# Kernel optimization log

Hardware: AMD Instinct MI355X
Metric: run time of the kernel (lower is better)

The kernel has to match this reference:

```python
"""Hybrid decoder trunk: interleaved dilated sliding-window attention and chunked spatial-gating MLP.

Layer i uses token mixer (i mod 2): even layers use causal LongNet-style dilated sliding-window
attention with three head groups, (window, dilation) = (128,1), (512,4), (2048,16). Their outputs
are merged per head by softmax-denominator weights. Odd layers use a causal chunked gMLP spatial
gating unit. Each mixer branch is widened Mamba-style: one input projection also yields a SiLU
gate of the branch width that multiplies the branch output before the single output projection.
There is no separate channel mixer. Pre-RMSNorm is applied before every sub-layer, residuals are
plain adds, and one final RMSNorm closes the trunk.

Inputs:  x (BATCH, SEQ, D_MODEL) float32, positions (BATCH, SEQ) int32, per-layer weights.
Output:  (BATCH, SEQ, D_MODEL).
"""
import jax, jax.numpy as jnp
from jax import lax

D_MODEL = 2048
BATCH = 4
SEQ = 2048
DEPTH = 4

N_HEADS = 16
HEAD_DIM = D_MODEL // N_HEADS
MIX_WIDTH = N_HEADS * HEAD_DIM
DIL_GROUPS = ((128, 1), (512, 4), (2048, 16))
N_GROUPS = len(DIL_GROUPS)
ROPE_THETA = 500000.0
ROT_DIM = HEAD_DIM // 4
CHUNK = 128
N_CH_GROUPS = 16
CH_GROUP = MIX_WIDTH // N_CH_GROUPS
RMS_EPS = 1e-6
LN_EPS = 1e-5
NEG_INF = -1e30
N_A = (DEPTH + 1) // 2
N_B = DEPTH // 2
A_IN = N_GROUPS * 3 * MIX_WIDTH + MIX_WIDTH
B_IN = 3 * MIX_WIDTH


def rmsnorm(x, g):
    xf = x.astype(jnp.float32)
    y = xf * lax.rsqrt(jnp.mean(xf * xf, axis=-1, keepdims=True) + RMS_EPS)
    return (y * g.astype(jnp.float32)).astype(x.dtype)


def partial_rope(t, positions):
    half = ROT_DIM // 2
    inv_freq = ROPE_THETA ** (-(jnp.arange(half, dtype=jnp.float32) * 2.0) / ROT_DIM)
    ang = positions.astype(jnp.float32)[..., None] * inv_freq
    cos = jnp.cos(ang)[:, :, None, :]
    sin = jnp.sin(ang)[:, :, None, :]
    tf = t.astype(jnp.float32)
    x1, x2 = tf[..., :half], tf[..., half:ROT_DIM]
    out = jnp.concatenate([x1 * cos - x2 * sin, x2 * cos + x1 * sin, tf[..., ROT_DIM:]], axis=-1)
    return out.astype(t.dtype)


def dilated_window_attention(q, k, v, window, dilation):
    """Causal dilated sliding-window attention.
    Query t attends to keys t - j*dilation, j = 0..window//dilation.
    Keys are gathered by stride: positions are split into `dilation` residue classes, and each
    class runs a banded window of window//dilation steps over 128-aligned blocks
    (current block + previous block).
    q, k, v: (B, S, H, E). Returns out (B, S, H, E) f32 and log-denominator lse (B, S, H) f32.
    """
    b, s, h, e = q.shape
    blk = window // dilation
    span = blk * dilation
    s_pad = -(-s // span) * span
    L = s_pad // dilation
    nb = L // blk
    pad = ((0, 0), (0, s_pad - s), (0, 0), (0, 0))

    def to_blocks(t):
        t = jnp.pad(t.astype(jnp.float32), pad).reshape(b, L, dilation, h, e)
        return t.transpose(0, 2, 1, 3, 4).reshape(b, dilation, nb, blk, h, e)

    def with_prev(t):
        prev = jnp.pad(t, ((0, 0), (0, 0), (1, 0), (0, 0), (0, 0), (0, 0)))[:, :, :-1]
        return jnp.concatenate([prev, t], axis=3)

    qb = to_blocks(q)
    kk = with_prev(to_blocks(k))
    vv = with_prev(to_blocks(v))
    scores = jnp.einsum('brnqhe,brnkhe->brnhqk', qb, kk) * (e ** -0.5)
    qi = jnp.arange(blk)[:, None]
    kj = jnp.arange(2 * blk)[None, :]
    dist = blk + qi - kj
    band = (dist >= 0) & (dist <= blk)
    has_prev = (jnp.arange(nb) > 0)[:, None, None] | (kj >= blk)[None]
    mask = band[None] & has_prev
    scores = jnp.where(mask[:, None], scores, NEG_INF)
    lse = jax.nn.logsumexp(scores, axis=-1)
    p = jnp.exp(scores - lse[..., None])
    out = jnp.einsum('brnhqk,brnkhe->brnqhe', p, vv)
    out = out.reshape(b, dilation, L, h, e).transpose(0, 2, 1, 3, 4).reshape(b, s_pad, h, e)[:, :s]
    lse = lse.transpose(0, 1, 2, 4, 3).reshape(b, dilation, L, h)
    lse = lse.transpose(0, 2, 1, 3).reshape(b, s_pad, h)[:, :s]
    return out, lse


def dilated_attention_layer(x, positions, norm_g, w_in, w_out):
    b, s, _ = x.shape
    hn = rmsnorm(x, norm_g)
    proj = hn @ w_in
    n_qkv = N_GROUPS * 3 * MIX_WIDTH
    qkv = proj[..., :n_qkv].reshape(b, s, N_GROUPS, 3, N_HEADS, HEAD_DIM)
    gate = proj[..., n_qkv:]
    outs, lses = [], []
    for g, (window, dilation) in enumerate(DIL_GROUPS):
        q = partial_rope(qkv[:, :, g, 0], positions)
        k = partial_rope(qkv[:, :, g, 1], positions)
        o, l = dilated_window_attention(q, k, qkv[:, :, g, 2], window, dilation)
        outs.append(o)
        lses.append(l)
    wts = jax.nn.softmax(jnp.stack(lses, axis=0), axis=0)
    mixed = jnp.sum(wts[..., None] * jnp.stack(outs, axis=0), axis=0)
    y = mixed.reshape(b, s, MIX_WIDTH).astype(x.dtype) * jax.nn.silu(gate)
    return x + y @ w_out


def chunked_spatial_gating_layer(x, norm_g, w_in, ln_g, ln_b, w_s, b_s, w_out):
    b, s, _ = x.shape
    hn = rmsnorm(x, norm_g)
    u, v, z = jnp.split(hn @ w_in, 3, axis=-1)
    u = jax.nn.gelu(u, approximate=False)
    v = jax.nn.gelu(v, approximate=False)
    vf = v.astype(jnp.float32)
    mu = jnp.mean(vf, axis=-1, keepdims=True)
    var = jnp.mean(jnp.square(vf - mu), axis=-1, keepdims=True)
    vn = (vf - mu) * lax.rsqrt(var + LN_EPS) * ln_g.astype(jnp.float32) + ln_b.astype(jnp.float32)
    nc = s // CHUNK
    vc = vn.reshape(b, nc, CHUNK, N_CH_GROUPS, CH_GROUP)
    causal = jnp.tril(jnp.ones((CHUNK, CHUNK), dtype=bool))
    wm = jnp.where(causal[None], w_s.astype(jnp.float32), 0.0)
    sv = jnp.einsum('gts,bnsgc->bntgc', wm, vc) + b_s.astype(jnp.float32).T[None, None, :, :, None]
    sgu = u.astype(jnp.float32) * sv.reshape(b, s, MIX_WIDTH)
    y = sgu.astype(x.dtype) * jax.nn.silu(z)
    return x + y @ w_out


def setup_inputs(seed: int = 0) -> dict:
    key = jax.random.key(seed)
    ks = jax.random.split(key, 14)
    f32 = jnp.float32
    x = jax.random.normal(ks[0], (BATCH, SEQ, D_MODEL), f32)
    positions = jnp.broadcast_to(jnp.arange(SEQ, dtype=jnp.int32)[None, :], (BATCH, SEQ))
    a_norm_g = 1.0 + 0.01 * jax.random.normal(ks[1], (N_A, D_MODEL), f32)
    a_w_in = jax.random.normal(ks[2], (N_A, D_MODEL, A_IN), f32) * D_MODEL ** -0.5
    a_w_out = jax.random.normal(ks[3], (N_A, MIX_WIDTH, D_MODEL), f32) * MIX_WIDTH ** -0.5
    b_norm_g = 1.0 + 0.01 * jax.random.normal(ks[4], (N_B, D_MODEL), f32)
    b_w_in = jax.random.normal(ks[5], (N_B, D_MODEL, B_IN), f32) * D_MODEL ** -0.5
    b_ln_g = 1.0 + 0.01 * jax.random.normal(ks[6], (N_B, MIX_WIDTH), f32)
    b_ln_b = 0.01 * jax.random.normal(ks[7], (N_B, MIX_WIDTH), f32)
    b_w_s = jax.random.normal(ks[8], (N_B, N_CH_GROUPS, CHUNK, CHUNK), f32) * CHUNK ** -0.5
    b_b_s = 1.0 + 0.02 * jax.random.normal(ks[9], (N_B, N_CH_GROUPS, CHUNK), f32)
    b_w_out = jax.random.normal(ks[10], (N_B, MIX_WIDTH, D_MODEL), f32) * MIX_WIDTH ** -0.5
    final_norm_g = 1.0 + 0.01 * jax.random.normal(ks[11], (D_MODEL,), f32)
    return {"x": x, "positions": positions,
            "a_norm_g": a_norm_g, "a_w_in": a_w_in, "a_w_out": a_w_out,
            "b_norm_g": b_norm_g, "b_w_in": b_w_in, "b_ln_g": b_ln_g, "b_ln_b": b_ln_b,
            "b_w_s": b_w_s, "b_b_s": b_b_s, "b_w_out": b_w_out,
            "final_norm_g": final_norm_g}


def reference(x, positions, a_norm_g, a_w_in, a_w_out, b_norm_g, b_w_in, b_ln_g, b_ln_b,
              b_w_s, b_b_s, b_w_out, final_norm_g):
    for i in range(DEPTH):
        j = i // 2
        if i % 2 == 0:
            x = dilated_attention_layer(x, positions, a_norm_g[j], a_w_in[j], a_w_out[j])
        else:
            x = chunked_spatial_gating_layer(x, b_norm_g[j], b_w_in[j], b_ln_g[j], b_ln_b[j],
                                             b_w_s[j], b_b_s[j], b_w_out[j])
    return rmsnorm(x, final_norm_g)
```

## Files before the change

kernel.hip:

```cpp
#include <hip/hip_runtime.h>
#include <hip/hip_cooperative_groups.h>
#include <cstdio>
#include <cstdint>
#include <cmath>
namespace cg = cooperative_groups;
#ifndef MK_PER_PHASE
#define MK_PER_PHASE 0
#endif
namespace pg8 {
#define PG8_LAS __attribute__((address_space(3)))
typedef unsigned short bf16_t;
typedef short bf16x8 __attribute__((ext_vector_type(8)));
typedef float f32x4 __attribute__((ext_vector_type(4)));
typedef unsigned u32x4 __attribute__((ext_vector_type(4)));
typedef int i32x4 __attribute__((ext_vector_type(4)));
constexpr int BM = 256, BK = 64, HALF = 128, HTB = HALF * BK * 2  , STAGE_BYTES = 8 * HTB, NXCD = 8, WGM = 8;

__host__ __device__ __forceinline__ int lds_byte(int r, int c) { const int st = (r >> 4) * 2 + (c >> 5), rr = r & 15, cc = c & 31, ob = rr * 64 + cc * 2; return st * 1024 + (ob ^ (((ob >> 9) & 1) << 5)); }
__host__ __device__ __forceinline__ void stage_rc(int b, int& R, int& C) { const int st = b / 1024, sb = b % 1024, swz = sb ^ (((sb >> 9) & 1) << 5); R = (st >> 1) * 16 + swz / 64; C = (st & 1) * 32 + (swz % 64) / 2; }
__host__ __device__ __forceinline__ int perm32(int rho) { const int n = rho >> 4, i = rho & 15; return 8 * (i >> 2) + 4 * n + (i & 3); }

struct Unit { int pm, pn; };
struct Gemm { const bf16_t* A; const bf16_t* Bt; int M, N, K; int bdil; };
__device__ __forceinline__ size_t b_tile_off(const Gemm& g, int pn, int K2) { const int t8 = pn & 7; const int r = (pn >> 3) * 2048 + (g.bdil == 1 ? 256 * t8 : (g.bdil == 4 ? 1024 * (t8 & 1) + (t8 >> 1) : 2 * t8)); return (size_t)r * K2 * 2; }

struct StaticOrder {
    int nM, nN, nwg, G, c;
    __host__ __device__ void init(int M, int N, int G_, int c_) { nM = M / BM; nN = N / BM; nwg = nM * nN; G = G_; c = c_; }
    __host__ __device__ bool next(int i, Unit& u) const {
        const long L = (long)i * G + c; if (L >= nwg) return false;
        int wgid = (int)L; { const int q = nwg / NXCD, r = nwg % NXCD, xcd = wgid % NXCD, off = wgid / NXCD; wgid = (xcd < r ? xcd * (q + 1) : r * (q + 1) + (xcd - r) * q) + off; }
        const int nig = WGM * nN, gid = wgid / nig, fm = gid * WGM, gsz = (nM - fm) < WGM ? (nM - fm) : WGM;
        u.pm = fm + ((wgid % nig) % gsz); u.pn = (wgid % nig) / gsz; return true;
    }
    __device__ __forceinline__ void a_ready(const Unit&) const {}
    __device__ __forceinline__ void done(const Unit&) const {}
};

__device__ __forceinline__ unsigned cvt_pk_bf16(float lo, float hi) { unsigned r; asm volatile("v_cvt_pk_bf16_f32 %0, %1, %2" : "=v"(r) : "v"(lo), "v"(hi)); return r; }
typedef float f32x2 __attribute__((ext_vector_type(2)));
__device__ __forceinline__ f32x2 gelu_pk(f32x2 v) {
    const f32x2 av = __builtin_elementwise_abs(v), d = av * 0.2316418882f + 1.0f;
    f32x2 t; t.x = __builtin_amdgcn_rcpf(d.x); t.y = __builtin_amdgcn_rcpf(d.y);
    f32x2 q = t * 0.5307027145f + (-0.7265760135f); q = q * t + 0.7107068705f; q = q * t + (-0.142248368f); q = q * t + 0.127414796f; q = q * t;
    const f32x2 s = (v * v) * (-0.72134752044f);
    f32x2 e; e.x = __builtin_amdgcn_exp2f(s.x); e.y = __builtin_amdgcn_exp2f(s.y);
    const f32x2 m = v * (q * e), r = v - m;
    f32x2 o; o.x = v.x < 0.f ? m.x : r.x; o.y = v.y < 0.f ? m.y : r.y; return o;
}

constexpr float C2 = 0.08838834764831845f * 1.4426950408889634f;
__device__ __forceinline__ float silu_f(float x) { return x * __builtin_amdgcn_rcpf(1.0f + __builtin_amdgcn_exp2f(-1.4426950408889634f * x)); }
__device__ __forceinline__ u32x4 pack8(const f32x4& v0, const f32x4& v1) { u32x4 w; w.x = cvt_pk_bf16(v0[0], v0[1]); w.y = cvt_pk_bf16(v0[2], v0[3]); w.z = cvt_pk_bf16(v1[0], v1[1]); w.w = cvt_pk_bf16(v1[2], v1[3]); return w; }
__device__ __forceinline__ void gelu8(f32x4& v0, f32x4& v1) { f32x2 a = gelu_pk((f32x2){v0[0], v0[1]}), b = gelu_pk((f32x2){v0[2], v0[3]}), c = gelu_pk((f32x2){v1[0], v1[1]}), d = gelu_pk((f32x2){v1[2], v1[3]});
    v0 = (f32x4){a.x, a.y, b.x, b.y}; v1 = (f32x4){c.x, c.y, d.x, d.y}; }

struct EpiA1 {
    static constexpr bool PERM = true, AFTER_DRAIN = false;
    bf16_t* QK; bf16_t* GATE; const float* COS; const float* SIN; float osc;
    __device__ __forceinline__ void operator()(const f32x4 (&acc)[2][2][4][2], const Unit& u, int wr, int wc, int fr, int fq) const {
        const int pn = u.pn; const int rowb = u.pm * BM + wr * 64 + fr;
        if (pn >= 48) {
            const int col0 = (pn - 48) * 256 + wc * 32 + 8 * fq;
#pragma unroll
            for (int ai = 0; ai < 2; ++ai)
#pragma unroll
                for (int m = 0; m < 4; ++m) { bf16_t* rowp = GATE + (size_t)(rowb + ai * HALF + m * 16) * 2048 + col0;
#pragma unroll
                    for (int bj = 0; bj < 2; ++bj) { f32x4 v0 = acc[ai][bj][m][0] * osc, v1 = acc[ai][bj][m][1] * osc;
#pragma unroll
                        for (int i = 0; i < 4; ++i) { v0[i] = silu_f(v0[i]); v1[i] = silu_f(v1[i]); }
                        *(u32x4*)(rowp + bj * HALF) = pack8(v0, v1); } }
        } else {
            const int g = pn >> 4, qk = (pn >> 3) & 1, hp = pn & 7, dsh = 2 * g, dm1 = (1 << dsh) - 1;
            const float sc = (qk == 0 ? C2 : 1.0f) * osc; const float sgn = fq < 2 ? -1.0f : 1.0f; const int e0 = wc * 32 + 8 * fq;
#pragma unroll
            for (int ai = 0; ai < 2; ++ai)
#pragma unroll
                for (int m = 0; m < 4; ++m) { const int row = rowb + ai * HALF + m * 16, b = row >> 11, s = row & 2047, p = ((s & dm1) << (11 - dsh)) | (s >> dsh);
                    f32x4 c0, c1, s0, s1;
                    if (wc == 0) { const float* cp = COS + (size_t)row * 16 + 8 * (fq & 1); const float* sp = SIN + (size_t)row * 16 + 8 * (fq & 1);
                        c0 = *(const f32x4*)cp; c1 = *(const f32x4*)(cp + 4); s0 = *(const f32x4*)sp; s1 = *(const f32x4*)(sp + 4); }
#pragma unroll
                    for (int bj = 0; bj < 2; ++bj) { f32x4 v0 = acc[ai][bj][m][0], v1 = acc[ai][bj][m][1];
                        if (wc == 0) {
#pragma unroll
                            for (int i = 0; i < 4; ++i) { const float p0 = __shfl_xor(v0[i], 32), p1 = __shfl_xor(v1[i], 32);
                                v0[i] = v0[i] * c0[i] + sgn * p0 * s0[i]; v1[i] = v1[i] * c1[i] + sgn * p1 * s1[i]; } }
                        v0 = v0 * sc; v1 = v1 * sc;
                        bf16_t* dst = QK + ((((size_t)((g * 2 + qk) * 4 + b) * 16 + (2 * hp + bj)) * 2048 + p) * 128 + e0);
                        *(u32x4*)dst = pack8(v0, v1); } }
        }
    }
};
struct EpiB1 {
    static constexpr bool PERM = true, AFTER_DRAIN = false;
    bf16_t* U; bf16_t* ZS;
    __device__ __forceinline__ void operator()(const f32x4 (&acc)[2][2][4][2], const Unit& u, int wr, int wc, int fr, int fq) const {
        const int pn = u.pn; const int rowb = u.pm * BM + wr * 64 + fr; const bool isz = pn >= 8;
        bf16_t* base = isz ? ZS : U; const int col0 = (pn & 7) * 256 + wc * 32 + 8 * fq;
#pragma unroll
        for (int ai = 0; ai < 2; ++ai)
#pragma unroll
            for (int m = 0; m < 4; ++m) { bf16_t* rowp = base + (size_t)(rowb + ai * HALF + m * 16) * 2048 + col0;
#pragma unroll
                for (int bj = 0; bj < 2; ++bj) { f32x4 v0 = acc[ai][bj][m][0], v1 = acc[ai][bj][m][1];
                    if (isz) {
#pragma unroll
                        for (int i = 0; i < 4; ++i) { v0[i] = silu_f(v0[i]); v1[i] = silu_f(v1[i]); }
                    } else gelu8(v0, v1);
                    *(u32x4*)(rowp + bj * HALF) = pack8(v0, v1); } }
    }
};
struct EpiPlain {
    static constexpr bool PERM = true, AFTER_DRAIN = false;
    bf16_t* O; float osc;
    __device__ __forceinline__ void operator()(const f32x4 (&acc)[2][2][4][2], const Unit& u, int wr, int wc, int fr, int fq) const {
        const int rowb = u.pm * BM + wr * 64 + fr; const int col0 = u.pn * BM + wc * 32 + 8 * fq;
#pragma unroll
        for (int ai = 0; ai < 2; ++ai)
#pragma unroll
            for (int m = 0; m < 4; ++m) { bf16_t* rowp = O + (size_t)(col0 >> 5) * 65536 + (size_t)(rowb + ai * HALF + m * 16) * 32 + (col0 & 31);
#pragma unroll
                for (int bj = 0; bj < 2; ++bj) *(u32x4*)(rowp + bj * 4 * 65536) = pack8(acc[ai][bj][m][0] * osc, acc[ai][bj][m][1] * osc); }
    }
};
struct EpiB2 {
    static constexpr bool PERM = true, AFTER_DRAIN = false;
    bf16_t* VT; float* STATS;
    __device__ __forceinline__ void operator()(const f32x4 (&acc)[2][2][4][2], const Unit& u, int wr, int wc, int fr, int fq) const {
        const int rowb = u.pm * BM + wr * 64 + fr; const int col0 = u.pn * BM + wc * 32 + 8 * fq;
        float s1[2][8], s2[2][8];
#pragma unroll
        for (int bj = 0; bj < 2; ++bj)
#pragma unroll
            for (int k = 0; k < 8; ++k) { s1[bj][k] = 0.f; s2[bj][k] = 0.f; }
#pragma unroll
        for (int ai = 0; ai < 2; ++ai)
#pragma unroll
            for (int m = 0; m < 4; ++m) { bf16_t* rowp = VT + (size_t)(col0 >> 5) * 65536 + (size_t)(rowb + ai * HALF + m * 16) * 32 + (col0 & 31);
#pragma unroll
                for (int bj = 0; bj < 2; ++bj) { f32x4 v0 = acc[ai][bj][m][0], v1 = acc[ai][bj][m][1]; gelu8(v0, v1);
#pragma unroll
                    for (int i = 0; i < 4; ++i) { s1[bj][i] += v0[i]; s2[bj][i] += v0[i] * v0[i]; s1[bj][4 + i] += v1[i]; s2[bj][4 + i] += v1[i] * v1[i]; }
                    *(u32x4*)(rowp + bj * 4 * 65536) = pack8(v0, v1); } }
#pragma unroll
        for (int bj = 0; bj < 2; ++bj)
#pragma unroll
            for (int k = 0; k < 8; ++k) {
#pragma unroll
                for (int o = 1; o < 16; o <<= 1) { s1[bj][k] += __shfl_xor(s1[bj][k], o); s2[bj][k] += __shfl_xor(s2[bj][k], o); }
                if (fr == 0) { float* sp = STATS + 2 * (size_t)(col0 + bj * HALF + k); atomicAdd(sp, s1[bj][k]); atomicAdd(sp + 1, s2[bj][k]); } }
    }
};
struct EpiOut {
    static constexpr bool PERM = false, AFTER_DRAIN = false;
    const float* base; float* out;
    __device__ __forceinline__ void operator()(const f32x4 (&acc)[2][2][4][2], const Unit& u, int wr, int wc, int fr, int fq) const {
        const int rowb = u.pm * BM + wr * 64 + fr; const int col0 = u.pn * BM + wc * 32 + 4 * fq;
#pragma unroll
        for (int ai = 0; ai < 2; ++ai)
#pragma unroll
            for (int m = 0; m < 4; ++m) { const size_t off = (size_t)(rowb + ai * HALF + m * 16) * 2048 + col0;
#pragma unroll
                for (int bj = 0; bj < 2; ++bj)
#pragma unroll
                    for (int n = 0; n < 2; ++n) { const f32x4 bs = *(const f32x4*)(base + off + bj * HALF + n * 16); *(f32x4*)(out + off + bj * HALF + n * 16) = bs + acc[ai][bj][m][n]; } }
    }
};
template <class Epi, class Sched, bool ALIGN_EPI = false, bool SP2 = false, bool F8 = false>
__device__ __forceinline__ void gemm_phase(PG8_LAS unsigned char* lds, const Gemm g, const Sched& S, const Epi& E) {
    int tid = threadIdx.x; asm volatile("" : "+v"(tid)); const int wid = __builtin_amdgcn_readfirstlane(tid >> 6), lane = tid & 63, wr = wid >> 2, wc = wid & 3, fr = lane & 15, fq = lane >> 4;
    const int K = F8 ? g.K / 2 : g.K, nt = K / BK;
    unsigned voffA[2], voffB[2];
#pragma unroll
    for (int i = 0; i < 2; ++i) { int R, C; stage_rc(tid * 16 + i * 8192, R, C); const int Rb = Epi::PERM ? ((R & ~31) + perm32(R & 31)) : R;
        voffA[i] = (unsigned)(R * K + C) * 2u; voffB[i] = (unsigned)(Rb * g.bdil * K + C) * 2u; }
    const size_t kstep = (size_t)(BK * 2);
    const size_t hstep = (size_t)HALF * K * 2;
    const size_t tstep = 2 * hstep;
    const size_t hstepB = (g.bdil == 16) ? (size_t)K * 2 : (size_t)HALF * g.bdil * K * 2;
    const unsigned ldsw = (unsigned)wid * 1024u;
    const int aoff = lds_byte(wr * 64 + fr, fq * 8), boff = lds_byte(wc * 32 + fr, fq * 8);
#define PG8_SA(b, h) (((b) * 2 + (h)) * HTB)
#define PG8_SB(b, h) ((4 + (b) * 2 + (h)) * HTB)
#define PG8_STAGE(bufoff, gbase, voff) do { _Pragma("unroll") for (int _i = 0; _i < 2; ++_i) \
        __builtin_amdgcn_global_load_lds((const unsigned*)((const char*)(gbase) + (voff)[_i]), (PG8_LAS unsigned*)(lds + (bufoff) + ldsw + _i * 8192), 16, 0, 0); } while (0)
#define PG8_LDA(dst, b, h) do { _Pragma("unroll") for (int m = 0; m < 4; ++m) _Pragma("unroll") for (int k = 0; k < 2; ++k) dst[m][k] = *(const PG8_LAS bf16x8*)(lds + PG8_SA(b, h) + aoff + m * 2048 + k * 1024); } while (0)
#define PG8_LDB(dst, b, h) do { _Pragma("unroll") for (int n = 0; n < 2; ++n) _Pragma("unroll") for (int k = 0; k < 2; ++k) dst[n][k] = *(const PG8_LAS bf16x8*)(lds + PG8_SB(b, h) + boff + n * 2048 + k * 1024); } while (0)
#define PG8_CAT8(x) __builtin_shufflevector(__builtin_bit_cast(i32x4, (x)[0]), __builtin_bit_cast(i32x4, (x)[1]), 0, 1, 2, 3, 4, 5, 6, 7)
#define PG8_MMA(ai, bj, At, Bt) do { __builtin_amdgcn_s_setprio(1); \
        if constexpr (F8) { _Pragma("unroll") for (int m = 0; m < 4; ++m) _Pragma("unroll") for (int n = 0; n < 2; ++n) \
            asm volatile("v_mfma_f32_16x16x128_f8f6f4 %0, %1, %2, %0" : "+v"(acc[ai][bj][m][n]) : "v"(PG8_CAT8(Bt[n])), "v"(PG8_CAT8(At[m]))); } \
        else { _Pragma("unroll") for (int m = 0; m < 4; ++m) _Pragma("unroll") for (int n = 0; n < 2; ++n) _Pragma("unroll") for (int k = 0; k < 2; ++k) \
            acc[ai][bj][m][n] = __builtin_amdgcn_mfma_f32_16x16x32_bf16(Bt[n][k], At[m][k], acc[ai][bj][m][n], 0, 0, 0); } \
        __builtin_amdgcn_s_setprio(0); } while (0)
#define PG8_WAIT_V(n) asm volatile("s_waitcnt vmcnt(" #n ")" ::: "memory")
#define PG8_WAIT_L(n) asm volatile("s_waitcnt lgkmcnt(" #n ")" ::: "memory")
#define PG8_BAR __builtin_amdgcn_s_barrier()
#define PG8_SCHED __builtin_amdgcn_sched_barrier(0)
    Unit cur, nxt; int ui = 0;
    if (!S.next(0, cur)) return;
    f32x4 acc[2][2][4][2];
#pragma unroll
    for (int a = 0; a < 2; ++a)
#pragma unroll
        for (int b = 0; b < 2; ++b)
#pragma unroll
            for (int m = 0; m < 4; ++m)
#pragma unroll
                for (int n = 0; n < 2; ++n) acc[a][b][m][n] = (f32x4){0.f, 0.f, 0.f, 0.f};
    bf16x8 At[4][2], B0[2][2], B1[2][2];
    const char* cA = (const char*)g.A + (size_t)cur.pm * tstep; const char* cB = (const char*)g.Bt + b_tile_off(g, cur.pn, K);
    S.a_ready(cur);
    if constexpr (SP2) {
        PG8_STAGE(PG8_SB(0, 0), cB, voffB); PG8_STAGE(PG8_SB(0, 1), cB + hstepB, voffB); PG8_STAGE(PG8_SA(0, 0), cA, voffA); PG8_STAGE(PG8_SA(0, 1), cA + hstep, voffA);
        if (wr == 1) PG8_BAR;
        PG8_WAIT_V(2); PG8_BAR;
        PG8_STAGE(PG8_SB(1, 0), cB + kstep, voffB); PG8_STAGE(PG8_SA(1, 0), cA + kstep, voffA); PG8_STAGE(PG8_SB(1, 1), cB + hstepB + kstep, voffB);
        PG8_WAIT_V(6); PG8_BAR;
    } else {
        PG8_STAGE(PG8_SB(0, 0), cB, voffB); PG8_STAGE(PG8_SA(0, 0), cA, voffA); PG8_STAGE(PG8_SB(0, 1), cB + hstepB, voffB); PG8_STAGE(PG8_SA(0, 1), cA + hstep, voffA);
        if (wr == 1) PG8_BAR;
        PG8_WAIT_V(4); PG8_BAR;
        PG8_STAGE(PG8_SB(1, 0), cB + kstep, voffB); PG8_STAGE(PG8_SA(1, 0), cA + kstep, voffA); PG8_STAGE(PG8_SB(1, 1), cB + hstepB + kstep, voffB);
        PG8_WAIT_V(6); PG8_BAR;
    }
    for (;;) {
        const bool has_next = S.next(ui + 1, nxt);
        const char* nA = has_next ? (const char*)g.A + (size_t)nxt.pm * tstep : cA; const char* nB = has_next ? (const char*)g.Bt + b_tile_off(g, nxt.pn, K) : cB;
        for (int t = 0; t < nt; t += 2) {
            const bool last = (t == nt - 2);
            const char* a1 = cA + (size_t)(t + 1) * kstep;
            const char* a2 = last ? nA : cA + (size_t)(t + 2) * kstep; const char* b2 = last ? nB : cB + (size_t)(t + 2) * kstep;
            const char* a3 = a2 + kstep; const char* b3 = b2 + kstep;
            if (last && has_next) S.a_ready(nxt);
            if constexpr (SP2) {
            PG8_LDB(B0, 0, 0); PG8_LDB(B1, 0, 1); PG8_SCHED; PG8_LDA(At, 0, 0); PG8_STAGE(PG8_SA(1, 1), a1 + hstep, voffA);
            PG8_WAIT_V(8); PG8_WAIT_L(0); PG8_BAR; PG8_MMA(0, 0, At, B0); PG8_MMA(0, 1, At, B1); PG8_BAR; PG8_SCHED;
            PG8_LDA(At, 0, 1); PG8_STAGE(PG8_SB(0, 0), b2, voffB); PG8_STAGE(PG8_SB(0, 1), b2 + hstepB, voffB); PG8_STAGE(PG8_SA(0, 0), a2, voffA);
            PG8_WAIT_V(8); PG8_WAIT_L(0); PG8_BAR; PG8_MMA(1, 0, At, B0); PG8_MMA(1, 1, At, B1); PG8_BAR; PG8_SCHED;
            PG8_LDB(B0, 1, 0); PG8_LDB(B1, 1, 1); PG8_SCHED; PG8_LDA(At, 1, 0); PG8_STAGE(PG8_SA(0, 1), a2 + hstep, voffA);
            PG8_WAIT_V(8); PG8_WAIT_L(0); PG8_BAR; PG8_MMA(0, 0, At, B0); PG8_MMA(0, 1, At, B1); PG8_BAR; PG8_SCHED;
            PG8_LDA(At, 1, 1); PG8_STAGE(PG8_SB(1, 0), b3, voffB); PG8_STAGE(PG8_SB(1, 1), b3 + hstepB, voffB); PG8_STAGE(PG8_SA(1, 0), a3, voffA);
            PG8_WAIT_V(8); PG8_WAIT_L(0); PG8_BAR; PG8_MMA(1, 0, At, B0); PG8_MMA(1, 1, At, B1); PG8_BAR; PG8_SCHED;
            } else {
            PG8_LDB(B0, 0, 0); PG8_SCHED; PG8_LDA(At, 0, 0); PG8_STAGE(PG8_SA(1, 1), a1 + hstep, voffA);
            PG8_WAIT_L(8); PG8_BAR; PG8_WAIT_L(0); PG8_MMA(0, 0, At, B0); PG8_BAR; PG8_SCHED;
            PG8_LDB(B1, 0, 1); PG8_STAGE(PG8_SB(0, 0), b2, voffB);
            PG8_BAR; PG8_WAIT_L(0); PG8_MMA(0, 1, At, B1); PG8_BAR;
            PG8_LDA(At, 0, 1); PG8_STAGE(PG8_SA(0, 0), a2, voffA);
            PG8_BAR; PG8_WAIT_L(0); PG8_MMA(1, 0, At, B0); PG8_BAR; PG8_SCHED;
            PG8_STAGE(PG8_SB(0, 1), b2 + hstepB, voffB);
            PG8_WAIT_V(6); PG8_BAR; PG8_MMA(1, 1, At, B1); PG8_BAR;
            PG8_LDB(B0, 1, 0); PG8_SCHED; PG8_LDA(At, 1, 0); PG8_STAGE(PG8_SA(0, 1), a2 + hstep, voffA);
            PG8_WAIT_L(8); PG8_BAR; PG8_WAIT_L(0); PG8_MMA(0, 0, At, B0); PG8_BAR; PG8_SCHED;
            PG8_LDB(B1, 1, 1); PG8_STAGE(PG8_SB(1, 0), b3, voffB);
            PG8_BAR; PG8_WAIT_L(0); PG8_MMA(0, 1, At, B1); PG8_BAR;
            PG8_LDA(At, 1, 1); PG8_STAGE(PG8_SA(1, 0), a3, voffA);
            PG8_BAR; PG8_WAIT_L(0); PG8_MMA(1, 0, At, B0); PG8_BAR; PG8_SCHED;
            PG8_STAGE(PG8_SB(1, 1), b3 + hstepB, voffB);
            PG8_WAIT_V(6); PG8_BAR; PG8_MMA(1, 1, At, B1); PG8_BAR;
            }
        }
        if constexpr (F8) asm volatile("s_nop 15\n\ts_nop 15" ::: "memory");
        if constexpr (ALIGN_EPI) { if (wr == 0) PG8_BAR; }
        if constexpr (!Epi::AFTER_DRAIN) { E(acc, cur, wr, wc, fr, fq); S.done(cur); }
        if (!has_next) break;
#pragma unroll
        for (int a = 0; a < 2; ++a)
#pragma unroll
            for (int b = 0; b < 2; ++b)
#pragma unroll
                for (int m = 0; m < 4; ++m)
#pragma unroll
                    for (int n = 0; n < 2; ++n) acc[a][b][m][n] = (f32x4){0.f, 0.f, 0.f, 0.f};
        cur = nxt; cA = nA; cB = nB; ++ui;
        if constexpr (ALIGN_EPI) { if (wr == 1) PG8_BAR; }
    }
    PG8_WAIT_V(0);
    if constexpr (!ALIGN_EPI) { if (wr == 0) PG8_BAR; }
    PG8_BAR;
    if constexpr (Epi::AFTER_DRAIN) { E.fused(acc, cur, wr, wc, fr, fq, lds, wid, lane); S.done(cur); }
#undef PG8_SA
#undef PG8_SB
#undef PG8_STAGE
#undef PG8_LDA
#undef PG8_LDB
#undef PG8_MMA
#undef PG8_CAT8
#undef PG8_WAIT_V
#undef PG8_WAIT_L
#undef PG8_BAR
#undef PG8_SCHED
}
}

constexpr int NWAVES = 8, NTHR = NWAVES * 64;
constexpr int BATCH = 4, SEQ = 2048, DM = 2048, MTOK = BATCH * SEQ;
constexpr int A_IN = 20480, B_IN = 6144, NA1 = 14336;
constexpr float RMS_EPS = 1e-6f, LN_EPS = 1e-5f;
constexpr size_t MiB = 1u << 20;
constexpr size_t SZ_ACT = (size_t)MTOK * DM * 2;
constexpr size_t WS_WAIN = 2 * MiB;
constexpr size_t WS_WAOUT = WS_WAIN + 2 * (size_t)A_IN * DM * 2;
constexpr size_t WS_WBIN = WS_WAOUT + 2 * (size_t)DM * DM * 2;
constexpr size_t WS_WBOUT = WS_WBIN + 2 * (size_t)B_IN * DM * 2;
constexpr size_t WS_WM = WS_WBOUT + 2 * (size_t)DM * DM * 2;
constexpr size_t WS_COS = WS_WM + 2 * 16 * 128 * 128 * 2;
constexpr size_t WS_SIN = WS_COS + (size_t)MTOK * 16 * 4;
constexpr size_t WS_STATS = WS_SIN + (size_t)MTOK * 16 * 4;
constexpr size_t WS_LSE = WS_STATS + 2 * (size_t)MTOK * 2 * 4;
constexpr size_t WS_X = WS_LSE + 3 * (size_t)MTOK * 16 * 4;
constexpr size_t WS_XN = WS_X + 2 * SZ_ACT;
constexpr size_t WS_QK = WS_XN + SZ_ACT;
constexpr size_t WS_VT = WS_QK + 6 * SZ_ACT;
constexpr size_t WS_GATE = WS_VT + 3 * SZ_ACT;
constexpr size_t WS_OG = WS_GATE + SZ_ACT;
constexpr size_t WS_Y = WS_OG + 3 * SZ_ACT;
constexpr size_t WS_END = WS_Y + SZ_ACT;
constexpr size_t WS_BAR = 65536;
constexpr int LDS_BYTES = 147456;

typedef unsigned short bf16;
typedef unsigned v4u __attribute__((ext_vector_type(4)));
typedef unsigned v2u __attribute__((ext_vector_type(2)));
typedef float f32x4 __attribute__((ext_vector_type(4)));
typedef float f32x2v __attribute__((ext_vector_type(2)));
typedef float f32x16 __attribute__((ext_vector_type(16)));
typedef short bf16x8 __attribute__((ext_vector_type(8)));
typedef __bf16 bf16x2_t __attribute__((ext_vector_type(2)));
#define LAS __attribute__((address_space(3)))
#define MFMA32(a, b, c) __builtin_amdgcn_mfma_f32_32x32x16_bf16((a), (b), (c), 0, 0, 0)
__device__ __forceinline__ unsigned pk2(float lo, float hi) { f32x2v v = {lo, hi}; bf16x2_t b = __builtin_convertvector(v, bf16x2_t); return __builtin_bit_cast(unsigned, b); }
__device__ __forceinline__ float bflo(unsigned w) { return __builtin_bit_cast(float, w << 16); }
__device__ __forceinline__ float bfhi(unsigned w) { return __builtin_bit_cast(float, w & 0xffff0000u); }
__device__ __forceinline__ float wave_sum(float v) {
#pragma unroll
    for (int o = 1; o < 64; o <<= 1) v += __shfl_xor(v, o);
    return v;
}

#define XB_TMO      128
#define XB_XCNT(j)  (256  + 64 * (j))
#define XB_XSUB(j)  (1280 + 64 * (j))
#define XB_XGEN(j)  (2304 + 64 * (j))
#define XB_TOP      3328
#define XB_TOPGEN   3392
#define XCD_BAR_WORDS 3456
#define XB_SPIN_CAP (1u << 18)

__device__ __forceinline__ unsigned xb_ld(unsigned* p)              { return __hip_atomic_load(p, __ATOMIC_RELAXED, __HIP_MEMORY_SCOPE_AGENT); }
__device__ __forceinline__ unsigned xb_add(unsigned* p, unsigned v) { return __hip_atomic_fetch_add(p, v, __ATOMIC_RELAXED, __HIP_MEMORY_SCOPE_AGENT); }
__device__ __forceinline__ unsigned xb_xcc_id() { return (unsigned)__builtin_amdgcn_s_getreg((3 << 11) | 20) & 0xFu; }
#define XB_SPIN(cond, bar) do { unsigned _sp = 0; while (cond) { __builtin_amdgcn_s_sleep(1); \
    if ((++_sp & 255u) == 0u) { if (xb_ld(&(bar)[XB_TMO])) break; if (_sp > XB_SPIN_CAP) { atomicAdd(&(bar)[XB_TMO], 1u); break; } } } } while (0)

struct XcdBarrier {
    unsigned* bar; unsigned x;
    volatile LAS unsigned* st;
};

__device__ __forceinline__ XcdBarrier xcd_barrier_post(unsigned* bar, volatile LAS unsigned* st) {
    XcdBarrier b; b.bar = bar; b.x = xb_xcc_id(); b.st = st;
    if (threadIdx.x == 0) (void)xb_add(&bar[XB_XCNT(b.x)], 1u);
    return b;
}
__device__ __forceinline__ void xcd_barrier_complete(unsigned* bar, unsigned x, unsigned& nloc, unsigned& nx) {
    const unsigned G = gridDim.x * gridDim.y * gridDim.z;
    unsigned sum, cnt, mine, sp = 0u;
    for (;;) {
        sum = 0u; cnt = 0u; mine = 0u;
#pragma unroll
        for (unsigned j = 0; j < 16; ++j) { const unsigned c = xb_ld(&bar[XB_XCNT(j)]); sum += c; cnt += (c > 0u) ? 1u : 0u; mine = (j == x) ? c : mine; }
        if (sum == G) break;
        __builtin_amdgcn_s_sleep(1);
        if ((++sp & 255u) == 0u) { if (xb_ld(&bar[XB_TMO])) break; if (sp > XB_SPIN_CAP) { atomicAdd(&bar[XB_TMO], 1u); break; } }
    }
    nloc = mine > 0u ? mine : 1u; nx = cnt > 0u ? cnt : 1u;
}

__device__ __forceinline__ void xcd_barrier(const XcdBarrier& b) {
    asm volatile("s_waitcnt vmcnt(0)" ::: "memory");
    __syncthreads();
    if (threadIdx.x == 0) {
        unsigned* bar = b.bar;
        __builtin_amdgcn_s_waitcnt(0);
        unsigned nloc = b.st[0], nx = b.st[1];
        if (nloc == 0u) { xcd_barrier_complete(bar, b.x, nloc, nx); b.st[0] = nloc; b.st[1] = nx; }
        const unsigned old = xb_add(&bar[XB_XSUB(b.x)], 1u);
        const unsigned gen = old / nloc;
        if (old + 1u == (gen + 1u) * nloc) {
            __builtin_amdgcn_fence(__ATOMIC_RELEASE, "agent");
            asm volatile("s_waitcnt vmcnt(0)" ::: "memory");
            const unsigned og = xb_add(&bar[XB_TOP], 1u);
            const unsigned tg = og / nx;
            if (og + 1u == (tg + 1u) * nx) xb_add(&bar[XB_TOPGEN], 1u);
            else XB_SPIN(xb_ld(&bar[XB_TOPGEN]) == tg, bar);
            __builtin_amdgcn_fence(__ATOMIC_ACQUIRE, "agent");
            xb_add(&bar[XB_XGEN(b.x)], 1u);
            asm volatile("s_waitcnt vmcnt(0)" ::: "memory");
        } else {
            XB_SPIN(xb_ld(&bar[XB_XGEN(b.x)]) == gen, bar);
            __builtin_amdgcn_fence(__ATOMIC_ACQUIRE, "agent");
            asm volatile("s_waitcnt vmcnt(0)" ::: "memory");
        }
    }
    __syncthreads();
}

__device__ __forceinline__ int launder(int v) { asm volatile("" : "+v"(v)); return v; }
struct Args {
    const float* x; const int* pos; const float* a_norm_g; const float* a_w_in; const float* a_w_out; const float* b_norm_g; const float* b_w_in;
    const float* b_ln_g; const float* b_ln_b; const float* b_w_s; const float* b_b_s; const float* b_w_out; const float* final_g;
    float* out; unsigned char* ws; double invf[16];
    int ph_lo, ph_hi;
};

__device__ __forceinline__ void p0_transpose_item(const float* W, int K, int N, bf16* WT, int row_off, LAS float* scr, int kb, int nb, int lane) {
    const int k0 = 64 * kb, n0 = 32 * nb;
#pragma unroll 8
    for (int i = 0; i < 32; ++i) { const int kk = 2 * i + (lane >> 5); scr[kk * 33 + (lane & 31)] = W[(size_t)(k0 + kk) * N + n0 + (lane & 31)]; }
    asm volatile("s_waitcnt lgkmcnt(0)" ::: "memory");
    const int c = lane & 7;
#pragma unroll
    for (int j = 0; j < 4; ++j) { const int n = (lane >> 3) + 8 * j; const LAS float* s = scr + (8 * c) * 33 + n;
        v4u o; o.x = pk2(s[0 * 33], s[1 * 33]); o.y = pk2(s[2 * 33], s[3 * 33]); o.z = pk2(s[4 * 33], s[5 * 33]); o.w = pk2(s[6 * 33], s[7 * 33]);
        *(v4u*)(WT + (size_t)(row_off + n0 + n) * K + k0 + 8 * c) = o; }
    asm volatile("s_waitcnt lgkmcnt(0)" ::: "memory");
}
constexpr float W8_SCALE = 32.0f;
__device__ __forceinline__ unsigned pk4_fp8(float a, float b, float c, float d) {
    a = fminf(fmaxf(a, -448.f), 448.f); b = fminf(fmaxf(b, -448.f), 448.f); c = fminf(fmaxf(c, -448.f), 448.f); d = fminf(fmaxf(d, -448.f), 448.f);
    int w = 0; w = __builtin_amdgcn_cvt_pk_fp8_f32(a, b, w, false); w = __builtin_amdgcn_cvt_pk_fp8_f32(c, d, w, true); return (unsigned)w; }
__device__ __forceinline__ void p0_transpose_item_f8(const float* W, int K, int N, unsigned char* WT, int row_off, LAS float* scr, int kb, int nb, int lane) {
    const int k0 = 64 * kb, n0 = 32 * nb;
#pragma unroll 8
    for (int i = 0; i < 32; ++i) { const int kk = 2 * i + (lane >> 5); scr[kk * 33 + (lane & 31)] = W[(size_t)(k0 + kk) * N + n0 + (lane & 31)] * W8_SCALE; }
    asm volatile("s_waitcnt lgkmcnt(0)" ::: "memory");
    const int c = lane & 7;
#pragma unroll
    for (int j = 0; j < 4; ++j) { const int n = (lane >> 3) + 8 * j; const LAS float* s = scr + (8 * c) * 33 + n;
        v2u o; o.x = pk4_fp8(s[0 * 33], s[1 * 33], s[2 * 33], s[3 * 33]); o.y = pk4_fp8(s[4 * 33], s[5 * 33], s[6 * 33], s[7 * 33]);
        *(v2u*)(WT + (size_t)(row_off + n0 + n) * K + k0 + 8 * c) = o; }
    asm volatile("s_waitcnt lgkmcnt(0)" ::: "memory");
}
template <int MODE  > __device__ __forceinline__ void rms_row(const float* xrow, const float* g, void* orow, int lane) {
    const f32x4* xr = (const f32x4*)xrow + lane; const f32x4* gr = (const f32x4*)g + lane;
    f32x4 v[8]; float s = 0.f;
#pragma unroll
    for (int j = 0; j < 8; ++j) { v[j] = xr[64 * j]; s += (v[j].x * v[j].x + v[j].y * v[j].y) + (v[j].z * v[j].z + v[j].w * v[j].w); }
    const float rstd = 1.0f / sqrtf(wave_sum(s) * (1.0f / DM) + RMS_EPS);
#pragma unroll
    for (int j = 0; j < 8; ++j) { const f32x4 gg = gr[64 * j]; const f32x4 y = v[j] * rstd * gg;
        if (MODE == 1) ((f32x4*)orow + lane)[64 * j] = y;
        else if (MODE == 2) ((unsigned*)orow + lane)[64 * j] = pk4_fp8(y.x, y.y, y.z, y.w);
        else { v2u w; w.x = pk2(y.x, y.y); w.y = pk2(y.z, y.w); ((v2u*)orow + lane)[64 * j] = w; } }
}

struct AttnUnit { unsigned uq, uk, uv; int p0, t0; unsigned orow; };
__device__ __forceinline__ AttnUnit attn_decode(int wu) {
    AttnUnit u; const int g = wu >> 12, rest = wu & 4095, qw = rest & 3, blk = (rest >> 2) & 15, h = (rest >> 6) & 15, b = rest >> 10;
    const int dsh = 2 * g; const bool has_prev = (blk & ((16 >> dsh) - 1)) != 0;
    u.uq = __builtin_amdgcn_readfirstlane((unsigned)((((g * 2 + 0) * 4 + b) * 16 + h) * 2048 + blk * 128 + qw * 32) * 256u);
    u.uk = __builtin_amdgcn_readfirstlane((unsigned)((((g * 2 + 1) * 4 + b) * 16 + h) * 2048) * 256u);
    u.uv = __builtin_amdgcn_readfirstlane((unsigned)(g * 2048 * 8192 + b * 64 * 65536 + h * 128 * 32) * 2u);
    u.p0 = __builtin_amdgcn_readfirstlane(blk * 128 - 128 + qw * 32); u.t0 = __builtin_amdgcn_readfirstlane(has_prev ? 0 : 4 - qw);
    u.orow = __builtin_amdgcn_readfirstlane((unsigned)(((g * 4 + b) * 16 + h) * 2048 + blk * 128 + qw * 32));
    return u;
}
__device__ __forceinline__ void attn_phase(const bf16* QK, const bf16* VT, bf16* OG, float* LSE, int gw, int NGW, int lane, LAS unsigned char* wl) {
    const int q = lane & 31, hh = lane >> 5;
    const int kperm = (q & 0x13) | ((q & 4) << 1) | ((q & 8) >> 1);
    const unsigned lq = (unsigned)(q * 128 + 8 * hh) * 2u, lk = (unsigned)(kperm * 128 + 8 * hh) * 2u, lv = (unsigned)(q * 32 + 8 * hh) * 2u;
    const char* QKc = (const char*)QK; const char* VTc = (const char*)VT;
    LAS bf16x8* qs = (LAS bf16x8*)(wl + lane * 16);
    bf16x8 kf[8], vf[4][2], vn[4][2];
#define ATT_LDKV(U, P, VD) do { const char* kp_ = QKc + ((U).uk + (unsigned)(P) * 256u + lk); const char* vp_ = VTc + ((U).uv + (unsigned)((P) >> 5) * 131072u + lv); \
        _Pragma("unroll") for (int c = 0; c < 8; ++c) kf[c] = *(const bf16x8*)(kp_ + 32 * c); \
        _Pragma("unroll") for (int db = 0; db < 4; ++db) { VD[db][0] = *(const bf16x8*)(vp_ + db * 2048); VD[db][1] = *(const bf16x8*)(vp_ + db * 2048 + 32); } } while (0)
    for (int wu = gw; wu < 3 * 4096; wu += NGW) {
        const AttnUnit u = attn_decode(wu);
        { const char* qp_ = QKc + (u.uq + lq);
#pragma unroll
          for (int c = 0; c < 8; ++c) qs[c * 64] = *(const bf16x8*)(qp_ + 32 * c); }
        ATT_LDKV(u, u.p0 + 32 * u.t0, vf);
        f32x16 O[4];
#pragma unroll
        for (int db = 0; db < 4; ++db)
#pragma unroll
            for (int i = 0; i < 16; ++i) O[db][i] = 0.f;
        float m = -INFINITY, l = 0.f;
        for (int t = u.t0; t < 5; ++t) {
            const int p0 = u.p0 + 32 * t;
            f32x16 S;
#pragma unroll
            for (int i = 0; i < 16; ++i) S[i] = 0.f;
#pragma unroll
            for (int c = 0; c < 8; ++c) { const bf16x8 qv = qs[c * 64]; S = MFMA32(kf[c], qv, S); }
            __builtin_amdgcn_sched_barrier(0);
            if (t < 4) { ATT_LDKV(u, p0 + 32, vn); }
            __builtin_amdgcn_sched_barrier(0);
            if (t == 0) {
#pragma unroll
                for (int i = 0; i < 16; ++i) { const int kt = 16 * (i >> 3) + 8 * hh + (i & 7); if (kt < q) S[i] = -INFINITY; }
            }
            if (t == 4) {
#pragma unroll
                for (int i = 0; i < 16; ++i) { const int kt = 16 * (i >> 3) + 8 * hh + (i & 7); if (kt > q) S[i] = -INFINITY; }
            }
            float mx = S[0];
#pragma unroll
            for (int i = 1; i < 16; ++i) mx = fmaxf(mx, S[i]);
            mx = fmaxf(mx, __shfl_xor(mx, 32));
            const float mn = fmaxf(m, mx), alpha = __builtin_amdgcn_exp2f(m - mn);
            float rs = 0.f;
#pragma unroll
            for (int i = 0; i < 16; ++i) { S[i] = __builtin_amdgcn_exp2f(S[i] - mn); rs += S[i]; }
            l = l * alpha + rs; m = mn;
#pragma unroll
            for (int db = 0; db < 4; ++db)
#pragma unroll
                for (int i = 0; i < 16; ++i) O[db][i] *= alpha;
            v4u w0, w1;
            w0.x = pk2(S[0], S[1]); w0.y = pk2(S[2], S[3]); w0.z = pk2(S[4], S[5]); w0.w = pk2(S[6], S[7]);
            w1.x = pk2(S[8], S[9]); w1.y = pk2(S[10], S[11]); w1.z = pk2(S[12], S[13]); w1.w = pk2(S[14], S[15]);
            const bf16x8 ps0 = __builtin_bit_cast(bf16x8, w0), ps1 = __builtin_bit_cast(bf16x8, w1);
#pragma unroll
            for (int db = 0; db < 4; ++db) { O[db] = MFMA32(vf[db][0], ps0, O[db]); O[db] = MFMA32(vf[db][1], ps1, O[db]); }
            __builtin_amdgcn_sched_barrier(0);
            if (t < 4) {
#pragma unroll
                for (int db = 0; db < 4; ++db) { vf[db][0] = vn[db][0]; vf[db][1] = vn[db][1]; } }
        }
        l += __shfl_xor(l, 32);
        const float inv = 1.0f / l, lse2 = m + __builtin_amdgcn_logf(l);
        bf16* op = OG + (size_t)(u.orow + q) * 128 + 4 * hh;
#pragma unroll
        for (int db = 0; db < 4; ++db)
#pragma unroll
            for (int i4 = 0; i4 < 4; ++i4) { v2u w; w.x = pk2(O[db][4 * i4] * inv, O[db][4 * i4 + 1] * inv); w.y = pk2(O[db][4 * i4 + 2] * inv, O[db][4 * i4 + 3] * inv);
                *(v2u*)(op + db * 32 + 8 * i4) = w; }
        if (hh == 0) LSE[u.orow + q] = lse2;
    }
#undef ATT_LDKV
}
__device__ __forceinline__ void merge_phase(const bf16* OG, const float* LSE, const bf16* GATE, bf16* Y, int gw, int NGW, int lane) {
    for (int row = gw; row < MTOK; row += NGW) { const int b = row >> 11, s = row & 2047;
#pragma unroll
        for (int j = 0; j < 4; ++j) { const int col = lane * 8 + 512 * j, h = col >> 7, e = col & 127;
            size_t r[3]; float lg[3];
#pragma unroll
            for (int g = 0; g < 3; ++g) { const int dsh = 2 * g, p = ((s & ((1 << dsh) - 1)) << (11 - dsh)) | (s >> dsh); r[g] = ((size_t)(g * 4 + b) * 16 + h) * 2048 + p; lg[g] = LSE[r[g]]; }
            const float mx = fmaxf(lg[0], fmaxf(lg[1], lg[2]));
            float w0 = __builtin_amdgcn_exp2f(lg[0] - mx), w1 = __builtin_amdgcn_exp2f(lg[1] - mx), w2 = __builtin_amdgcn_exp2f(lg[2] - mx);
            const float inv = 1.0f / (w0 + w1 + w2); w0 *= inv; w1 *= inv; w2 *= inv;
            const v4u a = *(const v4u*)(OG + r[0] * 128 + e), bb = *(const v4u*)(OG + r[1] * 128 + e), c = *(const v4u*)(OG + r[2] * 128 + e), gt = *(const v4u*)(GATE + (size_t)row * 2048 + col);
            v4u o;
#pragma unroll
            for (int k = 0; k < 4; ++k) {
                const float ylo = (w0 * bflo(a[k]) + w1 * bflo(bb[k]) + w2 * bflo(c[k])) * bflo(gt[k]);
                const float yhi = (w0 * bfhi(a[k]) + w1 * bfhi(bb[k]) + w2 * bfhi(c[k])) * bfhi(gt[k]);
                o[k] = pk2(ylo, yhi); }
            *(v4u*)(Y + (size_t)row * 2048 + col) = o; }
    }
}
__device__ __forceinline__ void sgu_phase(const bf16* VTB, const float* STATS, const float* LNG, const float* LNB, const bf16* WM, const float* BS, const bf16* U, const bf16* ZS, bf16* Y,
                                          int gw, int NGW, int lane) {
    const int r = lane & 31, hh = lane >> 5;
    for (int wu = gw; wu < 4096; wu += NGW) {
        const int cblk = wu & 3, g = (wu >> 2) & 15, chunk = (wu >> 6) & 15, b = wu >> 10;
        const int ch = g * 128 + cblk * 32 + r, tok0 = b * 2048 + chunk * 128;
        const float lng = LNG[ch], lnb = LNB[ch];
        bf16x8 af[8];
#pragma unroll
        for (int ks = 0; ks < 8; ++ks) { const int s0 = 16 * ks + 8 * hh;
            const v4u raw = *(const v4u*)(VTB + (size_t)((tok0 + 16 * ks) >> 5) * 65536 + (size_t)ch * 32 + ((16 * ks) & 31) + 8 * hh);
            const f32x4* st = (const f32x4*)(STATS + 2 * (size_t)(tok0 + s0));
            v4u o;
#pragma unroll
            for (int k = 0; k < 4; ++k) { const f32x4 sv = st[k];
                const float mu0 = sv.x * (1.0f / 2048), mu1 = sv.z * (1.0f / 2048);
                const float a0 = lng / sqrtf(fmaxf(sv.y * (1.0f / 2048) - mu0 * mu0, 0.f) + LN_EPS), a1 = lng / sqrtf(fmaxf(sv.w * (1.0f / 2048) - mu1 * mu1, 0.f) + LN_EPS);
                o[k] = pk2(bflo(raw[k]) * a0 + (lnb - mu0 * a0), bfhi(raw[k]) * a1 + (lnb - mu1 * a1)); }
            af[ks] = __builtin_bit_cast(bf16x8, o); }
#pragma unroll
        for (int tb = 0; tb < 4; ++tb) {
            f32x16 D;
#pragma unroll
            for (int i = 0; i < 16; ++i) D[i] = 0.f;
            const bf16* wp = WM + (size_t)(g * 128 + tb * 32 + r) * 128 + 8 * hh;
#pragma unroll
            for (int ks = 0; ks < 2 * tb + 2; ++ks) { const bf16x8 bfr = *(const bf16x8*)(wp + 16 * ks); D = MFMA32(af[ks], bfr, D); }
            const int t = tb * 32 + r; const float bs = BS[g * 128 + t];
            const size_t rowoff = (size_t)(tok0 + t) * 2048 + g * 128 + cblk * 32 + 4 * hh;
#pragma unroll
            for (int i4 = 0; i4 < 4; ++i4) { const v2u uu = *(const v2u*)(U + rowoff + 8 * i4), zz = *(const v2u*)(ZS + rowoff + 8 * i4);
                v2u w; w.x = pk2(bflo(uu.x) * (D[4 * i4] + bs) * bflo(zz.x), bfhi(uu.x) * (D[4 * i4 + 1] + bs) * bfhi(zz.x));
                w.y = pk2(bflo(uu.y) * (D[4 * i4 + 2] + bs) * bflo(zz.y), bfhi(uu.y) * (D[4 * i4 + 3] + bs) * bfhi(zz.y));
                *(v2u*)(Y + rowoff + 8 * i4) = w; }
        }
    }
}

constexpr int N_PHASES = 19;
__global__ void __launch_bounds__(NTHR) trunk_fwd(Args args) {
    extern __shared__ __attribute__((aligned(16))) unsigned char lds[];
    const int tid = threadIdx.x, lane = tid & 63, wave = __builtin_amdgcn_readfirstlane(tid >> 6);
    const int G = gridDim.x, bx = blockIdx.x;
    const int gw = bx * NWAVES + wave, NGW = G * NWAVES;
    unsigned char* ws = args.ws;
    bf16* WAin = (bf16*)(ws + WS_WAIN); bf16* WAout = (bf16*)(ws + WS_WAOUT); bf16* WBin = (bf16*)(ws + WS_WBIN); bf16* WBout = (bf16*)(ws + WS_WBOUT); bf16* WM = (bf16*)(ws + WS_WM);
    float* COS = (float*)(ws + WS_COS); float* SIN = (float*)(ws + WS_SIN); float* STATS = (float*)(ws + WS_STATS); float* LSE = (float*)(ws + WS_LSE);
    float* X = (float*)(ws + WS_X); bf16* XN = (bf16*)(ws + WS_XN); bf16* QK = (bf16*)(ws + WS_QK); bf16* VT = (bf16*)(ws + WS_VT); bf16* GATE = (bf16*)(ws + WS_GATE);
    bf16* OG = (bf16*)(ws + WS_OG); bf16* Y = (bf16*)(ws + WS_Y);
    bf16* U = OG; bf16* ZS = OG + (size_t)MTOK * 2048;
    const int lo = args.ph_lo, hi = args.ph_hi;
#define IN(k) (lo <= (k) && (k) < hi)
    volatile LAS unsigned* MISC = (volatile LAS unsigned*)((LAS unsigned char*)lds + 131072 + 320);
    if (tid < 32) MISC[tid] = 0u;
    unsigned* barw = (unsigned*)(ws + WS_BAR);
#if !MK_PER_PHASE
    if (bx == 0) for (int i = tid; i < XCD_BAR_WORDS; i += NTHR) __hip_atomic_store(barw + i, 0u, __ATOMIC_RELAXED, __HIP_MEMORY_SCOPE_AGENT);
#endif
    __syncthreads();
    XcdBarrier xbar; xbar.bar = barw; xbar.x = 0; xbar.st = MISC + 8;
#if MK_PER_PHASE
#define SEAM(k) do { } while (0)
#else
#define SEAM(k) do { if (IN(k) && IN((k) + 1)) xcd_barrier(xbar); } while (0)
#endif
    if (IN(0)) {
        LAS float* scr = (LAS float*)((LAS unsigned char*)lds + wave * 16384);
        constexpr int I_AIN = 32 * (A_IN / 32), I_SQ = 32 * (DM / 32), I_BIN = 32 * (B_IN / 32);
        constexpr int NITEMS = 2 * (I_AIN + I_SQ + I_BIN + I_SQ);
        for (int it = gw; it < NITEMS; it += NGW) {
            int r = it; const int j = r / (NITEMS / 2); r -= j * (NITEMS / 2);
            if (r < I_AIN) { const int nblk = A_IN / 32, kb = r / nblk, nb = r % nblk, sb = (nb * 32) / 2048;
                const int db = sb == 9 ? 6 : ((sb % 3) == 2 ? 7 + sb / 3 : 2 * (sb / 3) + (sb % 3));
                p0_transpose_item_f8(args.a_w_in + (size_t)j * DM * A_IN, DM, A_IN, (unsigned char*)WAin + (size_t)j * A_IN * DM, (db - sb) * 2048, scr, kb, nb, lane); continue; } r -= I_AIN;
            if (r < I_SQ) { p0_transpose_item(args.a_w_out + (size_t)j * DM * DM, DM, DM, WAout + (size_t)j * DM * DM, 0, scr, r / (DM / 32), r % (DM / 32), lane); continue; } r -= I_SQ;
            if (r < I_BIN) { const int nblk = B_IN / 32, kb = r / nblk, nb = r % nblk, sb = (nb * 32) / 2048;
                const int db = sb == 0 ? 0 : (sb == 1 ? 2 : 1);
                p0_transpose_item(args.b_w_in + (size_t)j * DM * B_IN, DM, B_IN, WBin + (size_t)j * B_IN * DM, (db - sb) * 2048, scr, kb, nb, lane); continue; } r -= I_BIN;
            p0_transpose_item(args.b_w_out + (size_t)j * DM * DM, DM, DM, WBout + (size_t)j * DM * DM, 0, scr, r / (DM / 32), r % (DM / 32), lane);
        }
        const int gt = bx * NTHR + tid, NGT = G * NTHR;
        for (int i = gt; i < 2 * 16 * 128 * 128 / 2; i += NGT) { const int e = 2 * i, s = e & 127, t = (e >> 7) & 127;
            const f32x2v w = *(const f32x2v*)(args.b_w_s + e); ((unsigned*)WM)[i] = pk2(s <= t ? w.x : 0.f, s + 1 <= t ? w.y : 0.f); }
        for (int i = gt; i < MTOK * 16; i += NGT) { const int tok = i >> 4, f = i & 15; const double rev = (double)args.pos[tok] * args.invf[f]; const float fr = (float)(rev - floor(rev));
            COS[i] = __builtin_amdgcn_cosf(fr); SIN[i] = __builtin_amdgcn_sinf(fr); }
        for (int i = gt; i < 2 * MTOK * 2; i += NGT) STATS[i] = 0.f;
        for (int m = gw; m < MTOK; m += NGW) rms_row<2>(args.x + (size_t)m * DM, args.a_norm_g, (unsigned char*)XN + (size_t)m * DM, lane);
    }
#if !MK_PER_PHASE
    cg::this_grid().sync();
    xbar = xcd_barrier_post(barw, MISC + 8);
#endif
    for (int rep = 0; rep < 2; ++rep) {
        const int P = 1 + 9 * rep;
        if (IN(P)) {
            const unsigned char* W = (const unsigned char*)WAin + (size_t)rep * A_IN * DM;
            { pg8::Gemm g{XN, (const bf16*)W, MTOK, NA1, DM, 1}; pg8::StaticOrder S; S.init(MTOK, NA1, G, bx); pg8::EpiA1 E{QK, GATE, COS, SIN, 1.0f / W8_SCALE};
              pg8::gemm_phase<pg8::EpiA1, pg8::StaticOrder, true, true, true>((LAS unsigned char*)lds, g, S, E); }
            for (int grp = 0; grp < 3; ++grp) {
                pg8::Gemm g{(const bf16*)(W + (size_t)(NA1 + grp * 2048) * DM), XN, 2048, MTOK, DM, 1 << (2 * grp)}; pg8::StaticOrder S; S.init(2048, MTOK, G, bx);
                pg8::EpiPlain E{VT + (size_t)grp * 2048 * 8192, 1.0f / W8_SCALE};
                pg8::gemm_phase<pg8::EpiPlain, pg8::StaticOrder, true, true, true>((LAS unsigned char*)lds, g, S, E); }
        }
        SEAM(P);
        if (IN(P + 1)) attn_phase(QK, VT, OG, LSE, gw, NGW, launder(lane), (LAS unsigned char*)lds + wave * 16384);
        SEAM(P + 1);
        if (IN(P + 2)) merge_phase(OG, LSE, GATE, Y, gw, NGW, launder(lane));
        SEAM(P + 2);
        if (IN(P + 3)) { pg8::Gemm g{Y, WAout + (size_t)rep * DM * DM, MTOK, DM, DM, 1}; pg8::StaticOrder S; S.init(MTOK, DM, G, bx); pg8::EpiOut E{rep == 0 ? args.x : X, X};
            pg8::gemm_phase<pg8::EpiOut, pg8::StaticOrder, true, true>((LAS unsigned char*)lds, g, S, E); }
        SEAM(P + 3);
        if (IN(P + 4)) { const int ln = launder(lane); const float* gn = args.b_norm_g + (size_t)rep * DM; for (int m = gw; m < MTOK; m += NGW) rms_row<0>(X + (size_t)m * DM, gn, XN + (size_t)m * DM, ln); }
        SEAM(P + 4);
        if (IN(P + 5)) {
            const bf16* W = WBin + (size_t)rep * B_IN * DM;
            { pg8::Gemm g{XN, W, MTOK, 4096, DM, 1}; pg8::StaticOrder S; S.init(MTOK, 4096, G, bx); pg8::EpiB1 E{U, ZS};
              pg8::gemm_phase<pg8::EpiB1, pg8::StaticOrder, true, true>((LAS unsigned char*)lds, g, S, E); }
            { pg8::Gemm g{W + (size_t)4096 * DM, XN, 2048, MTOK, DM, 1}; pg8::StaticOrder S; S.init(2048, MTOK, G, bx); pg8::EpiB2 E{VT, STATS + (size_t)rep * MTOK * 2};
              pg8::gemm_phase<pg8::EpiB2, pg8::StaticOrder, true, true>((LAS unsigned char*)lds, g, S, E); }
        }
        SEAM(P + 5);
        if (IN(P + 6)) sgu_phase(VT, STATS + (size_t)rep * MTOK * 2, args.b_ln_g + (size_t)rep * DM, args.b_ln_b + (size_t)rep * DM, WM + (size_t)rep * 16 * 128 * 128, args.b_b_s + (size_t)rep * 16 * 128, U, ZS, Y, gw, NGW, launder(lane));
        SEAM(P + 6);
        if (IN(P + 7)) { pg8::Gemm g{Y, WBout + (size_t)rep * DM * DM, MTOK, DM, DM, 1}; pg8::StaticOrder S; S.init(MTOK, DM, G, bx); pg8::EpiOut E{X, X};
            pg8::gemm_phase<pg8::EpiOut, pg8::StaticOrder, true, true>((LAS unsigned char*)lds, g, S, E); }
        SEAM(P + 7);
        if (IN(P + 8)) { const int ln = launder(lane);
            if (rep == 0) { const float* gn = args.a_norm_g + DM; for (int m = gw; m < MTOK; m += NGW) rms_row<2>(X + (size_t)m * DM, gn, (unsigned char*)XN + (size_t)m * DM, ln); }
            else { for (int m = gw; m < MTOK; m += NGW) rms_row<1>(X + (size_t)m * DM, args.final_g, args.out + (size_t)m * DM, ln); }
        }
        if (rep == 0) SEAM(P + 8);
    }
#undef IN
#undef SEAM
}

extern "C" void kernel_launch(void* const* d_in, const int* in_sizes, int n_in, void* d_out, int out_size, void* d_ws, size_t ws_size, hipStream_t stream) {
    static int grid = 0;
    if (grid == 0) {
        if (n_in != 13 || in_sizes[0] != MTOK * DM || out_size != MTOK * DM || ws_size < WS_END) { fprintf(stderr, "kernel_launch: unexpected shapes / workspace (n_in %d, in0 %d, out %d, ws %zu, need %zu)\n", n_in, n_in > 0 ? in_sizes[0] : -1, out_size, ws_size, (size_t)WS_END); grid = -1; return; }
        int dev = 0, cus = 0, per_cu = 0;
        if (hipGetDevice(&dev) != hipSuccess || hipDeviceGetAttribute(&cus, hipDeviceAttributeMultiprocessorCount, dev) != hipSuccess) { grid = -1; return; }
        if (hipFuncSetAttribute((const void*)trunk_fwd, hipFuncAttributeMaxDynamicSharedMemorySize, LDS_BYTES) != hipSuccess) { fprintf(stderr, "kernel_launch: hipFuncSetAttribute failed\n"); grid = -1; return; }
        if (hipOccupancyMaxActiveBlocksPerMultiprocessor(&per_cu, (const void*)trunk_fwd, NTHR, LDS_BYTES) != hipSuccess || per_cu < 1) { fprintf(stderr, "kernel_launch: occupancy query failed (%d)\n", per_cu); (void)hipGetLastError(); grid = -1; return; }
        grid = cus * per_cu;
    }
    if (grid < 0) return;
    Args a{};
    a.x = (const float*)d_in[0]; a.pos = (const int*)d_in[1]; a.a_norm_g = (const float*)d_in[2]; a.a_w_in = (const float*)d_in[3]; a.a_w_out = (const float*)d_in[4];
    a.b_norm_g = (const float*)d_in[5]; a.b_w_in = (const float*)d_in[6]; a.b_ln_g = (const float*)d_in[7]; a.b_ln_b = (const float*)d_in[8]; a.b_w_s = (const float*)d_in[9];
    a.b_b_s = (const float*)d_in[10]; a.b_w_out = (const float*)d_in[11]; a.final_g = (const float*)d_in[12];
    a.out = (float*)d_out; a.ws = (unsigned char*)d_ws;
    for (int i = 0; i < 16; ++i) a.invf[i] = pow(500000.0, -(double)i / 16.0) / 6.283185307179586476925;
#if MK_PER_PHASE
    for (int p = 0; p < N_PHASES; ++p) { a.ph_lo = p; a.ph_hi = p + 1; hipLaunchKernelGGL(trunk_fwd, dim3(grid), dim3(NTHR), LDS_BYTES, stream, a); }
#else
    a.ph_lo = 0; a.ph_hi = N_PHASES;
    void* kargs[] = {&a};
    const hipError_t e = hipLaunchCooperativeKernel((const void*)trunk_fwd, dim3(grid), dim3(NTHR), kargs, LDS_BYTES, stream);
    if (e != hipSuccess) fprintf(stderr, "kernel_launch: cooperative launch failed: %s (grid %d)\n", hipGetErrorString(e), grid);
#endif
}
```

Before: 2.176 ms.

## Fuse RMSNorm into GEMM epilogues, merge GEMMs into multi-problem phases, use FP8 Q/K/V

```diff
diff --git a/kernel.hip b/kernel.hip
--- a/kernel.hip
+++ b/kernel.hip
@@ -4,9 +4,16 @@
 #include <cstdint>
 #include <cmath>
 namespace cg = cooperative_groups;
+#ifndef A_VG_FP8
+#define A_VG_FP8 1
+#endif
+#ifndef A_GATE_BF16
+#define A_GATE_BF16 1
+#endif
 #ifndef MK_PER_PHASE
 #define MK_PER_PHASE 0
 #endif
+__device__ __forceinline__ int lane_id() { int l; asm volatile("v_mbcnt_lo_u32_b32 %0, -1, 0\n\tv_mbcnt_hi_u32_b32 %0, -1, %0" : "=v"(l)); return l; }
 namespace pg8 {
 #define PG8_LAS __attribute__((address_space(3)))
 typedef unsigned short bf16_t;
@@ -20,10 +27,8 @@
 __host__ __device__ __forceinline__ void stage_rc(int b, int& R, int& C) { const int st = b / 1024, sb = b % 1024, swz = sb ^ (((sb >> 9) & 1) << 5); R = (st >> 1) * 16 + swz / 64; C = (st & 1) * 32 + (swz % 64) / 2; }
 __host__ __device__ __forceinline__ int perm32(int rho) { const int n = rho >> 4, i = rho & 15; return 8 * (i >> 2) + 4 * n + (i & 3); }
 
-struct Unit { int pm, pn; };
-struct Gemm { const bf16_t* A; const bf16_t* Bt; int M, N, K; int bdil; };
-__device__ __forceinline__ size_t b_tile_off(const Gemm& g, int pn, int K2) { const int t8 = pn & 7; const int r = (pn >> 3) * 2048 + (g.bdil == 1 ? 256 * t8 : (g.bdil == 4 ? 1024 * (t8 & 1) + (t8 >> 1) : 2 * t8)); return (size_t)r * K2 * 2; }
-
+struct Unit { int pm, pn, k; };
+struct Prob { const char* A; const char* B; int nM, nN, bdil; };
 struct StaticOrder {
     int nM, nN, nwg, G, c;
     __host__ __device__ void init(int M, int N, int G_, int c_) { nM = M / BM; nN = N / BM; nwg = nM * nN; G = G_; c = c_; }
@@ -36,6 +41,31 @@
     __device__ __forceinline__ void a_ready(const Unit&) const {}
     __device__ __forceinline__ void done(const Unit&) const {}
 };
+struct MultiOrder {
+    Prob p0, p1, p2, p3; int np, G, c, rowbytes;
+    __device__ __forceinline__ static void map(const Prob& P, int wgid, Unit& u) {
+        const int nM = P.nM, nN = P.nN, nwg = nM * nN;
+        { const int q = nwg / NXCD, r = nwg % NXCD, xcd = wgid % NXCD, off = wgid / NXCD; wgid = (xcd < r ? xcd * (q + 1) : r * (q + 1) + (xcd - r) * q) + off; }
+        const int nig = WGM * nN, gid = wgid / nig, fm = gid * WGM, gsz = (nM - fm) < WGM ? (nM - fm) : WGM;
+        u.pm = fm + ((wgid % nig) % gsz); u.pn = (wgid % nig) / gsz;
+    }
+    __device__ __forceinline__ bool next(int i, Unit& u) const {
+        long L = (long)i * G + c;
+        { const int n = p0.nM * p0.nN; if (L < n) { map(p0, (int)L, u); u.k = 0; return true; } L -= n; }
+        if (np > 1) { const int n = p1.nM * p1.nN; if (L < n) { map(p1, (int)L, u); u.k = 1; return true; } L -= n; }
+        if (np > 2) { const int n = p2.nM * p2.nN; if (L < n) { map(p2, (int)L, u); u.k = 2; return true; } L -= n; }
+        if (np > 3) { const int n = p3.nM * p3.nN; if (L < n) { map(p3, (int)L, u); u.k = 3; return true; } L -= n; }
+        return false;
+    }
+    __device__ __forceinline__ const char* selA(int k) const { return k == 0 ? p0.A : (k == 1 ? p1.A : (k == 2 ? p2.A : p3.A)); }
+    __device__ __forceinline__ const char* selB(int k) const { return k == 0 ? p0.B : (k == 1 ? p1.B : (k == 2 ? p2.B : p3.B)); }
+    __device__ __forceinline__ int bdil(const Unit& u) const { return u.k == 0 ? p0.bdil : (u.k == 1 ? p1.bdil : (u.k == 2 ? p2.bdil : p3.bdil)); }
+    __device__ __forceinline__ const char* a_base(const Unit& u) const { return selA(u.k) + (size_t)u.pm * 256 * rowbytes; }
+    __device__ __forceinline__ const char* b_base(const Unit& u) const { const int d = bdil(u), t8 = u.pn & 7; const int r = (u.pn >> 3) * 2048 + (d == 1 ? 256 * t8 : (d == 4 ? 1024 * (t8 & 1) + (t8 >> 1) : 2 * t8)); return selB(u.k) + (size_t)r * rowbytes; }
+    __device__ __forceinline__ void a_ready(const Unit&) const {}
+    __device__ __forceinline__ void done(const Unit&) const {}
+};
+
 
 __device__ __forceinline__ unsigned cvt_pk_bf16(float lo, float hi) { unsigned r; asm volatile("v_cvt_pk_bf16_f32 %0, %1, %2" : "=v"(r) : "v"(lo), "v"(hi)); return r; }
 typedef float f32x2 __attribute__((ext_vector_type(2)));
@@ -57,54 +87,57 @@
 
 struct EpiA1 {
     static constexpr bool PERM = true, AFTER_DRAIN = false;
-    bf16_t* QK; bf16_t* GATE; const float* COS; const float* SIN; float osc;
+    bf16_t* QK; bf16_t* GATE; const float* COS; const float* SIN; float osc; int pn0; const float* rss;
     __device__ __forceinline__ void operator()(const f32x4 (&acc)[2][2][4][2], const Unit& u, int wr, int wc, int fr, int fq) const {
-        const int pn = u.pn; const int rowb = u.pm * BM + wr * 64 + fr;
+        const int pn = u.pn + pn0; const int rowb = u.pm * BM + wr * 64 + fr;
         if (pn >= 48) {
             const int col0 = (pn - 48) * 256 + wc * 32 + 8 * fq;
 #pragma unroll
             for (int ai = 0; ai < 2; ++ai)
 #pragma unroll
-                for (int m = 0; m < 4; ++m) { bf16_t* rowp = GATE + (size_t)(rowb + ai * HALF + m * 16) * 2048 + col0;
-#pragma unroll
-                    for (int bj = 0; bj < 2; ++bj) { f32x4 v0 = acc[ai][bj][m][0] * osc, v1 = acc[ai][bj][m][1] * osc;
+                for (int m = 0; m < 4; ++m) { bf16_t* rowp = GATE + (size_t)(rowb + ai * HALF + m * 16) * 2048 + col0; const float rs = osc * __builtin_amdgcn_rsqf(rss[rowb + ai * HALF + m * 16] * (1.0f / 2048) + 1e-6f);
+#pragma unroll
+                    for (int bj = 0; bj < 2; ++bj) { f32x4 v0 = acc[ai][bj][m][0] * rs, v1 = acc[ai][bj][m][1] * rs;
 #pragma unroll
                         for (int i = 0; i < 4; ++i) { v0[i] = silu_f(v0[i]); v1[i] = silu_f(v1[i]); }
                         *(u32x4*)(rowp + bj * HALF) = pack8(v0, v1); } }
         } else {
             const int g = pn >> 4, qk = (pn >> 3) & 1, hp = pn & 7, dsh = 2 * g, dm1 = (1 << dsh) - 1;
-            const float sc = (qk == 0 ? C2 : 1.0f) * osc; const float sgn = fq < 2 ? -1.0f : 1.0f; const int e0 = wc * 32 + 8 * fq;
+            const float sc = osc; const float sgn = fq < 2 ? -1.0f : 1.0f; const int e0 = wc * 32 + 8 * fq;
 #pragma unroll
             for (int ai = 0; ai < 2; ++ai)
 #pragma unroll
                 for (int m = 0; m < 4; ++m) { const int row = rowb + ai * HALF + m * 16, b = row >> 11, s = row & 2047, p = ((s & dm1) << (11 - dsh)) | (s >> dsh);
-                    f32x4 c0, c1, s0, s1;
+                    f32x4 c0, c1, s0, s1; const float scr = sc * __builtin_amdgcn_rsqf(rss[row] * (1.0f / 2048) + 1e-6f);
                     if (wc == 0) { const float* cp = COS + (size_t)row * 16 + 8 * (fq & 1); const float* sp = SIN + (size_t)row * 16 + 8 * (fq & 1);
-                        c0 = *(const f32x4*)cp; c1 = *(const f32x4*)(cp + 4); s0 = *(const f32x4*)sp; s1 = *(const f32x4*)(sp + 4); }
+                        c0 = *(const f32x4*)cp; c1 = *(const f32x4*)(cp + 4); s0 = *(const f32x4*)sp; s1 = *(const f32x4*)(sp + 4);
+                        }
 #pragma unroll
                     for (int bj = 0; bj < 2; ++bj) { f32x4 v0 = acc[ai][bj][m][0], v1 = acc[ai][bj][m][1];
                         if (wc == 0) {
 #pragma unroll
                             for (int i = 0; i < 4; ++i) { const float p0 = __shfl_xor(v0[i], 32), p1 = __shfl_xor(v1[i], 32);
                                 v0[i] = v0[i] * c0[i] + sgn * p0 * s0[i]; v1[i] = v1[i] * c1[i] + sgn * p1 * s1[i]; } }
-                        v0 = v0 * sc; v1 = v1 * sc;
-                        bf16_t* dst = QK + ((((size_t)((g * 2 + qk) * 4 + b) * 16 + (2 * hp + bj)) * 2048 + p) * 128 + e0);
-                        *(u32x4*)dst = pack8(v0, v1); } }
+                        v0 = v0 * scr; v1 = v1 * scr;
+                        unsigned char* dst = (unsigned char*)QK + ((((size_t)((g * 2 + qk) * 4 + b) * 16 + (2 * hp + bj)) * 2048 + p) * 128 + e0);
+                        int w0 = 0, w1 = 0; w0 = __builtin_amdgcn_cvt_pk_fp8_f32(v0[0], v0[1], w0, false); w0 = __builtin_amdgcn_cvt_pk_fp8_f32(v0[2], v0[3], w0, true);
+                        w1 = __builtin_amdgcn_cvt_pk_fp8_f32(v1[0], v1[1], w1, false); w1 = __builtin_amdgcn_cvt_pk_fp8_f32(v1[2], v1[3], w1, true);
+                        *(unsigned long long*)dst = ((unsigned long long)(unsigned)w1 << 32) | (unsigned)w0; } }
         }
     }
 };
 struct EpiB1 {
     static constexpr bool PERM = true, AFTER_DRAIN = false;
-    bf16_t* U; bf16_t* ZS;
+    bf16_t* U; bf16_t* ZS; const float* rss;
     __device__ __forceinline__ void operator()(const f32x4 (&acc)[2][2][4][2], const Unit& u, int wr, int wc, int fr, int fq) const {
         const int pn = u.pn; const int rowb = u.pm * BM + wr * 64 + fr; const bool isz = pn >= 8;
         bf16_t* base = isz ? ZS : U; const int col0 = (pn & 7) * 256 + wc * 32 + 8 * fq;
 #pragma unroll
         for (int ai = 0; ai < 2; ++ai)
 #pragma unroll
-            for (int m = 0; m < 4; ++m) { bf16_t* rowp = base + (size_t)(rowb + ai * HALF + m * 16) * 2048 + col0;
-#pragma unroll
-                for (int bj = 0; bj < 2; ++bj) { f32x4 v0 = acc[ai][bj][m][0], v1 = acc[ai][bj][m][1];
+            for (int m = 0; m < 4; ++m) { bf16_t* rowp = base + (size_t)(rowb + ai * HALF + m * 16) * 2048 + col0; const float rs = __builtin_amdgcn_rsqf(rss[rowb + ai * HALF + m * 16] * (1.0f / 2048) + 1e-6f);
+#pragma unroll
+                for (int bj = 0; bj < 2; ++bj) { f32x4 v0 = acc[ai][bj][m][0] * rs, v1 = acc[ai][bj][m][1] * rs;
                     if (isz) {
 #pragma unroll
                         for (int i = 0; i < 4; ++i) { v0[i] = silu_f(v0[i]); v1[i] = silu_f(v1[i]); }
@@ -114,72 +147,106 @@
 };
 struct EpiPlain {
     static constexpr bool PERM = true, AFTER_DRAIN = false;
-    bf16_t* O; float osc;
+    bf16_t* O; float osc; const float* rss; int dsh;
     __device__ __forceinline__ void operator()(const f32x4 (&acc)[2][2][4][2], const Unit& u, int wr, int wc, int fr, int fq) const {
         const int rowb = u.pm * BM + wr * 64 + fr; const int col0 = u.pn * BM + wc * 32 + 8 * fq;
 #pragma unroll
-        for (int ai = 0; ai < 2; ++ai)
-#pragma unroll
-            for (int m = 0; m < 4; ++m) { bf16_t* rowp = O + (size_t)(col0 >> 5) * 65536 + (size_t)(rowb + ai * HALF + m * 16) * 32 + (col0 & 31);
-#pragma unroll
-                for (int bj = 0; bj < 2; ++bj) *(u32x4*)(rowp + bj * 4 * 65536) = pack8(acc[ai][bj][m][0] * osc, acc[ai][bj][m][1] * osc); }
+        for (int bj = 0; bj < 2; ++bj) { const int c = col0 + bj * HALF, p = c & 2047, Lm1 = (2048 >> dsh) - 1; const float* rp = rss + (c & ~2047) + ((p & Lm1) << dsh) + (p >> (11 - dsh));
+            f32x4 r0, r1;
+#pragma unroll
+            for (int k = 0; k < 4; ++k) { r0[k] = osc * __builtin_amdgcn_rsqf(rp[k << dsh] * (1.0f / 2048) + 1e-6f); r1[k] = osc * __builtin_amdgcn_rsqf(rp[(k + 4) << dsh] * (1.0f / 2048) + 1e-6f); }
+#pragma unroll
+            for (int ai = 0; ai < 2; ++ai)
+#pragma unroll
+                for (int m = 0; m < 4; ++m) { bf16_t* rowp = O + (size_t)((c >> 5)) * 65536 + (size_t)(rowb + ai * HALF + m * 16) * 32 + (c & 31);
+                    *(u32x4*)rowp = pack8(acc[ai][bj][m][0] * r0, acc[ai][bj][m][1] * r1); } }
     }
 };
 struct EpiB2 {
     static constexpr bool PERM = true, AFTER_DRAIN = false;
-    bf16_t* VT; float* STATS;
+    bf16_t* VT; float* STATS; const float* rss;
+    __device__ __forceinline__ static float row16_sum(float v) {
+        v += __builtin_bit_cast(float, __builtin_amdgcn_update_dpp(0, __builtin_bit_cast(int, v), 0xB1, 0xf, 0xf, true));
+        v += __builtin_bit_cast(float, __builtin_amdgcn_update_dpp(0, __builtin_bit_cast(int, v), 0x4E, 0xf, 0xf, true));
+        v += __builtin_bit_cast(float, __builtin_amdgcn_update_dpp(0, __builtin_bit_cast(int, v), 0x141, 0xf, 0xf, true));
+        v += __builtin_bit_cast(float, __builtin_amdgcn_update_dpp(0, __builtin_bit_cast(int, v), 0x140, 0xf, 0xf, true));
+        return v; }
     __device__ __forceinline__ void operator()(const f32x4 (&acc)[2][2][4][2], const Unit& u, int wr, int wc, int fr, int fq) const {
         const int rowb = u.pm * BM + wr * 64 + fr; const int col0 = u.pn * BM + wc * 32 + 8 * fq;
-        float s1[2][8], s2[2][8];
-#pragma unroll
-        for (int bj = 0; bj < 2; ++bj)
-#pragma unroll
-            for (int k = 0; k < 8; ++k) { s1[bj][k] = 0.f; s2[bj][k] = 0.f; }
-#pragma unroll
-        for (int ai = 0; ai < 2; ++ai)
-#pragma unroll
-            for (int m = 0; m < 4; ++m) { bf16_t* rowp = VT + (size_t)(col0 >> 5) * 65536 + (size_t)(rowb + ai * HALF + m * 16) * 32 + (col0 & 31);
-#pragma unroll
-                for (int bj = 0; bj < 2; ++bj) { f32x4 v0 = acc[ai][bj][m][0], v1 = acc[ai][bj][m][1]; gelu8(v0, v1);
-#pragma unroll
-                    for (int i = 0; i < 4; ++i) { s1[bj][i] += v0[i]; s2[bj][i] += v0[i] * v0[i]; s1[bj][4 + i] += v1[i]; s2[bj][4 + i] += v1[i] * v1[i]; }
-                    *(u32x4*)(rowp + bj * 4 * 65536) = pack8(v0, v1); } }
-#pragma unroll
-        for (int bj = 0; bj < 2; ++bj)
-#pragma unroll
-            for (int k = 0; k < 8; ++k) {
-#pragma unroll
-                for (int o = 1; o < 16; o <<= 1) { s1[bj][k] += __shfl_xor(s1[bj][k], o); s2[bj][k] += __shfl_xor(s2[bj][k], o); }
-                if (fr == 0) { float* sp = STATS + 2 * (size_t)(col0 + bj * HALF + k); atomicAdd(sp, s1[bj][k]); atomicAdd(sp + 1, s2[bj][k]); } }
+#pragma unroll
+        for (int bj = 0; bj < 2; ++bj) {
+            float s1[8], s2[8]; f32x4 r0 = *(const f32x4*)(rss + col0 + bj * HALF), r1 = *(const f32x4*)(rss + col0 + bj * HALF + 4);
+#pragma unroll
+            for (int k = 0; k < 4; ++k) { r0[k] = __builtin_amdgcn_rsqf(r0[k] * (1.0f / 2048) + 1e-6f); r1[k] = __builtin_amdgcn_rsqf(r1[k] * (1.0f / 2048) + 1e-6f); }
+#pragma unroll
+            for (int k = 0; k < 8; ++k) { s1[k] = 0.f; s2[k] = 0.f; }
+#pragma unroll
+            for (int ai = 0; ai < 2; ++ai)
+#pragma unroll
+                for (int m = 0; m < 4; ++m) { bf16_t* rowp = VT + (size_t)((col0 >> 5) + 4 * bj) * 65536 + (size_t)(rowb + ai * HALF + m * 16) * 32 + (col0 & 31);
+                    f32x4 v0 = acc[ai][bj][m][0] * r0, v1 = acc[ai][bj][m][1] * r1; gelu8(v0, v1);
+#pragma unroll
+                    for (int i = 0; i < 4; ++i) { s1[i] += v0[i]; s2[i] += v0[i] * v0[i]; s1[4 + i] += v1[i]; s2[4 + i] += v1[i] * v1[i]; }
+                    *(u32x4*)rowp = pack8(v0, v1); }
+#pragma unroll
+            for (int k = 0; k < 8; ++k) { const float a = row16_sum(s1[k]), b = row16_sum(s2[k]);
+                if (fr == 0) { float* sp = STATS + 2 * (size_t)(col0 + bj * HALF + k); atomicAdd(sp, a); atomicAdd(sp + 1, b); } }
+            asm volatile("" ::: "memory");
+        }
+    }
+};
+struct EpiAllA {
+    static constexpr bool PERM = true, AFTER_DRAIN = false;
+    EpiA1 e1; EpiPlain ev; int kv0;
+    __device__ __forceinline__ void operator()(const f32x4 (&acc)[2][2][4][2], const Unit& u, int wr, int wc, int fr, int fq) const {
+        if (u.k < kv0) e1(acc, u, wr, wc, fr, fq);
+        else { EpiPlain e = ev; e.O += (size_t)(u.k - kv0) * 2048 * 8192; e.dsh = 2 * (u.k - kv0); e(acc, u, wr, wc, fr, fq); }
+    }
+};
+struct EpiAllB {
+    static constexpr bool PERM = true, AFTER_DRAIN = false;
+    EpiB1 e1; EpiB2 e2;
+    __device__ __forceinline__ void operator()(const f32x4 (&acc)[2][2][4][2], const Unit& u, int wr, int wc, int fr, int fq) const {
+        if (u.k == 0) e1(acc, u, wr, wc, fr, fq); else e2(acc, u, wr, wc, fr, fq);
     }
 };
 struct EpiOut {
     static constexpr bool PERM = false, AFTER_DRAIN = false;
-    const float* base; float* out;
+    const float* base; float* out; const float* gn; bf16_t* xb; unsigned char* x8; float* rss;
     __device__ __forceinline__ void operator()(const f32x4 (&acc)[2][2][4][2], const Unit& u, int wr, int wc, int fr, int fq) const {
         const int rowb = u.pm * BM + wr * 64 + fr; const int col0 = u.pn * BM + wc * 32 + 4 * fq;
+        f32x4 gv[2][2];
+        if (gn) {
+#pragma unroll
+            for (int bj = 0; bj < 2; ++bj)
+#pragma unroll
+                for (int n = 0; n < 2; ++n) gv[bj][n] = *(const f32x4*)(gn + col0 + bj * HALF + n * 16); }
 #pragma unroll
         for (int ai = 0; ai < 2; ++ai)
 #pragma unroll
-            for (int m = 0; m < 4; ++m) { const size_t off = (size_t)(rowb + ai * HALF + m * 16) * 2048 + col0;
+            for (int m = 0; m < 4; ++m) { const int row = rowb + ai * HALF + m * 16; const size_t off = (size_t)row * 2048 + col0; float ss = 0.f;
 #pragma unroll
                 for (int bj = 0; bj < 2; ++bj)
 #pragma unroll
-                    for (int n = 0; n < 2; ++n) { const f32x4 bs = *(const f32x4*)(base + off + bj * HALF + n * 16); *(f32x4*)(out + off + bj * HALF + n * 16) = bs + acc[ai][bj][m][n]; } }
+                    for (int n = 0; n < 2; ++n) { const f32x4 bs = *(const f32x4*)(base + off + bj * HALF + n * 16); const f32x4 x = bs + acc[ai][bj][m][n]; *(f32x4*)(out + off + bj * HALF + n * 16) = x;
+                        if (gn) { ss += (x[0] * x[0] + x[1] * x[1]) + (x[2] * x[2] + x[3] * x[3]); const f32x4 y = x * gv[bj][n];
+                            unsigned lo = cvt_pk_bf16(y[0], y[1]), hi = cvt_pk_bf16(y[2], y[3]); *(unsigned long long*)(xb + off + bj * HALF + n * 16) = ((unsigned long long)hi << 32) | lo;
+                            if (x8) { int w = 0; w = __builtin_amdgcn_cvt_pk_fp8_f32(y[0], y[1], w, false); w = __builtin_amdgcn_cvt_pk_fp8_f32(y[2], y[3], w, true); *(int*)(x8 + off + bj * HALF + n * 16) = w; } } }
+                if (gn) { ss += __shfl_xor(ss, 16); ss += __shfl_xor(ss, 32); if (fq == 0) atomicAdd(rss + row, ss); } }
     }
 };
 template <class Epi, class Sched, bool ALIGN_EPI = false, bool SP2 = false, bool F8 = false>
-__device__ __forceinline__ void gemm_phase(PG8_LAS unsigned char* lds, const Gemm g, const Sched& S, const Epi& E) {
-    int tid = threadIdx.x; asm volatile("" : "+v"(tid)); const int wid = __builtin_amdgcn_readfirstlane(tid >> 6), lane = tid & 63, wr = wid >> 2, wc = wid & 3, fr = lane & 15, fq = lane >> 4;
-    const int K = F8 ? g.K / 2 : g.K, nt = K / BK;
-    unsigned voffA[2], voffB[2];
-#pragma unroll
-    for (int i = 0; i < 2; ++i) { int R, C; stage_rc(tid * 16 + i * 8192, R, C); const int Rb = Epi::PERM ? ((R & ~31) + perm32(R & 31)) : R;
-        voffA[i] = (unsigned)(R * K + C) * 2u; voffB[i] = (unsigned)(Rb * g.bdil * K + C) * 2u; }
+__device__ __forceinline__ void gemm_phase(PG8_LAS unsigned char* lds, const int Kel, const Sched& S, const Epi& E, const int wave_) {
+    const int tid = wave_ * 64 + ::lane_id(); const int wid = __builtin_amdgcn_readfirstlane(tid >> 6), lane = tid & 63, wr = wid >> 2, wc = wid & 3, fr = lane & 15, fq = lane >> 4;
+    const int K = F8 ? Kel / 2 : Kel, nt = K / BK;
+    unsigned voffA[2], voffB[2]; size_t hstepB;
+#pragma unroll
+    for (int i = 0; i < 2; ++i) { int R, C; stage_rc(tid * 16 + i * 8192, R, C); voffA[i] = (unsigned)(R * K + C) * 2u; }
+#define PG8_SETB(dil) do { const int d_ = (dil); _Pragma("unroll") for (int i = 0; i < 2; ++i) { int R, C; stage_rc(tid * 16 + i * 8192, R, C); const int Rb = Epi::PERM ? ((R & ~31) + perm32(R & 31)) : R; \
+        voffB[i] = (unsigned)(Rb * d_ * K + C) * 2u; } hstepB = (d_ == 16) ? (size_t)K * 2 : (size_t)HALF * d_ * K * 2; } while (0)
     const size_t kstep = (size_t)(BK * 2);
     const size_t hstep = (size_t)HALF * K * 2;
     const size_t tstep = 2 * hstep;
-    const size_t hstepB = (g.bdil == 16) ? (size_t)K * 2 : (size_t)HALF * g.bdil * K * 2;
     const unsigned ldsw = (unsigned)wid * 1024u;
     const int aoff = lds_byte(wr * 64 + fr, fq * 8), boff = lds_byte(wc * 32 + fr, fq * 8);
 #define PG8_SA(b, h) (((b) * 2 + (h)) * HTB)
@@ -211,7 +278,7 @@
 #pragma unroll
                 for (int n = 0; n < 2; ++n) acc[a][b][m][n] = (f32x4){0.f, 0.f, 0.f, 0.f};
     bf16x8 At[4][2], B0[2][2], B1[2][2];
-    const char* cA = (const char*)g.A + (size_t)cur.pm * tstep; const char* cB = (const char*)g.Bt + b_tile_off(g, cur.pn, K);
+    const char* cA = S.a_base(cur); const char* cB = S.b_base(cur); PG8_SETB(S.bdil(cur));
     S.a_ready(cur);
     if constexpr (SP2) {
         PG8_STAGE(PG8_SB(0, 0), cB, voffB); PG8_STAGE(PG8_SB(0, 1), cB + hstepB, voffB); PG8_STAGE(PG8_SA(0, 0), cA, voffA); PG8_STAGE(PG8_SA(0, 1), cA + hstep, voffA);
@@ -228,13 +295,13 @@
     }
     for (;;) {
         const bool has_next = S.next(ui + 1, nxt);
-        const char* nA = has_next ? (const char*)g.A + (size_t)nxt.pm * tstep : cA; const char* nB = has_next ? (const char*)g.Bt + b_tile_off(g, nxt.pn, K) : cB;
+        const char* nA = has_next ? S.a_base(nxt) : cA; const char* nB = has_next ? S.b_base(nxt) : cB;
         for (int t = 0; t < nt; t += 2) {
             const bool last = (t == nt - 2);
             const char* a1 = cA + (size_t)(t + 1) * kstep;
             const char* a2 = last ? nA : cA + (size_t)(t + 2) * kstep; const char* b2 = last ? nB : cB + (size_t)(t + 2) * kstep;
             const char* a3 = a2 + kstep; const char* b3 = b2 + kstep;
-            if (last && has_next) S.a_ready(nxt);
+            if (last && has_next) { S.a_ready(nxt); PG8_SETB(S.bdil(nxt)); }
             if constexpr (SP2) {
             PG8_LDB(B0, 0, 0); PG8_LDB(B1, 0, 1); PG8_SCHED; PG8_LDA(At, 0, 0); PG8_STAGE(PG8_SA(1, 1), a1 + hstep, voffA);
             PG8_WAIT_V(8); PG8_WAIT_L(0); PG8_BAR; PG8_MMA(0, 0, At, B0); PG8_MMA(0, 1, At, B1); PG8_BAR; PG8_SCHED;
@@ -288,6 +355,7 @@
 #undef PG8_LDA
 #undef PG8_LDB
 #undef PG8_MMA
+#undef PG8_SETB
 #undef PG8_CAT8
 #undef PG8_WAIT_V
 #undef PG8_WAIT_L
@@ -318,7 +386,9 @@
 constexpr size_t WS_GATE = WS_VT + 3 * SZ_ACT;
 constexpr size_t WS_OG = WS_GATE + SZ_ACT;
 constexpr size_t WS_Y = WS_OG + 3 * SZ_ACT;
-constexpr size_t WS_END = WS_Y + SZ_ACT;
+constexpr size_t WS_XN8 = WS_Y + SZ_ACT;
+constexpr size_t WS_RSS = WS_XN8 + SZ_ACT / 2;
+constexpr size_t WS_END = WS_RSS + 4 * (size_t)MTOK * 4;
 constexpr size_t WS_BAR = 65536;
 constexpr int LDS_BYTES = 147456;
 
@@ -357,13 +427,14 @@
     if ((++_sp & 255u) == 0u) { if (xb_ld(&(bar)[XB_TMO])) break; if (_sp > XB_SPIN_CAP) { atomicAdd(&(bar)[XB_TMO], 1u); break; } } } } while (0)
 
 struct XcdBarrier {
+    int w;
     unsigned* bar; unsigned x;
     volatile LAS unsigned* st;
 };
 
-__device__ __forceinline__ XcdBarrier xcd_barrier_post(unsigned* bar, volatile LAS unsigned* st) {
-    XcdBarrier b; b.bar = bar; b.x = xb_xcc_id(); b.st = st;
-    if (threadIdx.x == 0) (void)xb_add(&bar[XB_XCNT(b.x)], 1u);
+__device__ __forceinline__ XcdBarrier xcd_barrier_post(unsigned* bar, volatile LAS unsigned* st, int w) {
+    XcdBarrier b; b.w = w; b.bar = bar; b.x = xb_xcc_id(); b.st = st;
+    if (w == 0 && lane_id() == 0) (void)xb_add(&bar[XB_XCNT(b.x)], 1u);
     return b;
 }
 __device__ __forceinline__ void xcd_barrier_complete(unsigned* bar, unsigned x, unsigned& nloc, unsigned& nx) {
@@ -383,7 +454,7 @@
 __device__ __forceinline__ void xcd_barrier(const XcdBarrier& b) {
     asm volatile("s_waitcnt vmcnt(0)" ::: "memory");
     __syncthreads();
-    if (threadIdx.x == 0) {
+    if (b.w == 0 && lane_id() == 0) {
         unsigned* bar = b.bar;
         __builtin_amdgcn_s_waitcnt(0);
         unsigned nloc = b.st[0], nx = b.st[1];
@@ -409,6 +480,7 @@
     __syncthreads();
 }
 
+__device__ __forceinline__ int launder_s(int v) { asm volatile("" : "+s"(v)); return v; }
 __device__ __forceinline__ int launder(int v) { asm volatile("" : "+v"(v)); return v; }
 struct Args {
     const float* x; const int* pos; const float* a_norm_g; const float* a_w_in; const float* a_w_out; const float* b_norm_g; const float* b_w_in;
@@ -419,8 +491,11 @@
 
 __device__ __forceinline__ void p0_transpose_item(const float* W, int K, int N, bf16* WT, int row_off, LAS float* scr, int kb, int nb, int lane) {
     const int k0 = 64 * kb, n0 = 32 * nb;
-#pragma unroll 8
-    for (int i = 0; i < 32; ++i) { const int kk = 2 * i + (lane >> 5); scr[kk * 33 + (lane & 31)] = W[(size_t)(k0 + kk) * N + n0 + (lane & 31)]; }
+    float wv[32];
+#pragma unroll
+    for (int i = 0; i < 32; ++i) wv[i] = W[(size_t)(k0 + 2 * i + (lane >> 5)) * N + n0 + (lane & 31)];
+#pragma unroll
+    for (int i = 0; i < 32; ++i) scr[(2 * i + (lane >> 5)) * 33 + (lane & 31)] = wv[i];
     asm volatile("s_waitcnt lgkmcnt(0)" ::: "memory");
     const int c = lane & 7;
 #pragma unroll
@@ -435,8 +510,11 @@
     int w = 0; w = __builtin_amdgcn_cvt_pk_fp8_f32(a, b, w, false); w = __builtin_amdgcn_cvt_pk_fp8_f32(c, d, w, true); return (unsigned)w; }
 __device__ __forceinline__ void p0_transpose_item_f8(const float* W, int K, int N, unsigned char* WT, int row_off, LAS float* scr, int kb, int nb, int lane) {
     const int k0 = 64 * kb, n0 = 32 * nb;
-#pragma unroll 8
-    for (int i = 0; i < 32; ++i) { const int kk = 2 * i + (lane >> 5); scr[kk * 33 + (lane & 31)] = W[(size_t)(k0 + kk) * N + n0 + (lane & 31)] * W8_SCALE; }
+    float wv[32];
+#pragma unroll
+    for (int i = 0; i < 32; ++i) wv[i] = W[(size_t)(k0 + 2 * i + (lane >> 5)) * N + n0 + (lane & 31)];
+#pragma unroll
+    for (int i = 0; i < 32; ++i) scr[(2 * i + (lane >> 5)) * 33 + (lane & 31)] = wv[i] * W8_SCALE;
     asm volatile("s_waitcnt lgkmcnt(0)" ::: "memory");
     const int c = lane & 7;
 #pragma unroll
@@ -445,7 +523,7 @@
         *(v2u*)(WT + (size_t)(row_off + n0 + n) * K + k0 + 8 * c) = o; }
     asm volatile("s_waitcnt lgkmcnt(0)" ::: "memory");
 }
-template <int MODE  > __device__ __forceinline__ void rms_row(const float* xrow, const float* g, void* orow, int lane) {
+template <bool OB16, bool OF32, bool OF8> __device__ __forceinline__ void rms_row(const float* xrow, const float* g, bf16* o16, float* o32, unsigned char* o8, int lane) {
     const f32x4* xr = (const f32x4*)xrow + lane; const f32x4* gr = (const f32x4*)g + lane;
     f32x4 v[8]; float s = 0.f;
 #pragma unroll
@@ -453,97 +531,127 @@
     const float rstd = 1.0f / sqrtf(wave_sum(s) * (1.0f / DM) + RMS_EPS);
 #pragma unroll
     for (int j = 0; j < 8; ++j) { const f32x4 gg = gr[64 * j]; const f32x4 y = v[j] * rstd * gg;
-        if (MODE == 1) ((f32x4*)orow + lane)[64 * j] = y;
-        else if (MODE == 2) ((unsigned*)orow + lane)[64 * j] = pk4_fp8(y.x, y.y, y.z, y.w);
-        else { v2u w; w.x = pk2(y.x, y.y); w.y = pk2(y.z, y.w); ((v2u*)orow + lane)[64 * j] = w; } }
-}
-
-struct AttnUnit { unsigned uq, uk, uv; int p0, t0; unsigned orow; };
-__device__ __forceinline__ AttnUnit attn_decode(int wu) {
-    AttnUnit u; const int g = wu >> 12, rest = wu & 4095, qw = rest & 3, blk = (rest >> 2) & 15, h = (rest >> 6) & 15, b = rest >> 10;
+        if (OF32) ((f32x4*)o32 + lane)[64 * j] = y;
+        if (OF8) ((unsigned*)o8 + lane)[64 * j] = pk4_fp8(y.x, y.y, y.z, y.w);
+        if (OB16) { v2u w; w.x = pk2(y.x, y.y); w.y = pk2(y.z, y.w); ((v2u*)o16 + lane)[64 * j] = w; } }
+}
+
+constexpr float C2S = 0.08838834764831845f * 1.4426950408889634f;
+constexpr int ATT_KP = 144, ATT_VP = 80;
+constexpr int ATT_KB = 32 * ATT_KP, ATT_VB = 128 * ATT_VP, ATT_BUF = ATT_KB + ATT_VB;
+__device__ __forceinline__ bf16x8 f8x8_to_bf16x8(v2u w) {
+    const f32x2v a = __builtin_amdgcn_cvt_pk_f32_fp8((int)w.x, false), b = __builtin_amdgcn_cvt_pk_f32_fp8((int)w.x, true), c = __builtin_amdgcn_cvt_pk_f32_fp8((int)w.y, false), d = __builtin_amdgcn_cvt_pk_f32_fp8((int)w.y, true);
+    v4u o; o.x = pk2(a.x, a.y); o.y = pk2(b.x, b.y); o.z = pk2(c.x, c.y); o.w = pk2(d.x, d.y); return __builtin_bit_cast(bf16x8, o); }
+struct AttPair { unsigned uq, uk, uv, orow; int j0, g; };
+__device__ __forceinline__ AttPair att_decode(int pi, int grp, int qw) {
+    AttPair d; const int uid = 2 * pi + grp, g = 2 - (uid >> 10), rest = uid & 1023, blk = rest & 15, h = (rest >> 4) & 15, b = rest >> 8;
     const int dsh = 2 * g; const bool has_prev = (blk & ((16 >> dsh) - 1)) != 0;
-    u.uq = __builtin_amdgcn_readfirstlane((unsigned)((((g * 2 + 0) * 4 + b) * 16 + h) * 2048 + blk * 128 + qw * 32) * 256u);
-    u.uk = __builtin_amdgcn_readfirstlane((unsigned)((((g * 2 + 1) * 4 + b) * 16 + h) * 2048) * 256u);
-    u.uv = __builtin_amdgcn_readfirstlane((unsigned)(g * 2048 * 8192 + b * 64 * 65536 + h * 128 * 32) * 2u);
-    u.p0 = __builtin_amdgcn_readfirstlane(blk * 128 - 128 + qw * 32); u.t0 = __builtin_amdgcn_readfirstlane(has_prev ? 0 : 4 - qw);
-    u.orow = __builtin_amdgcn_readfirstlane((unsigned)(((g * 4 + b) * 16 + h) * 2048 + blk * 128 + qw * 32));
-    return u;
-}
-__device__ __forceinline__ void attn_phase(const bf16* QK, const bf16* VT, bf16* OG, float* LSE, int gw, int NGW, int lane, LAS unsigned char* wl) {
-    const int q = lane & 31, hh = lane >> 5;
+    d.j0 = __builtin_amdgcn_readfirstlane(has_prev ? 0 : 4); d.g = __builtin_amdgcn_readfirstlane(g);
+    d.uq = __builtin_amdgcn_readfirstlane((unsigned)((((g * 2 + 0) * 4 + b) * 16 + h) * 2048 + blk * 128 + qw * 32) * 128u);
+    d.uk = __builtin_amdgcn_readfirstlane((unsigned)((((g * 2 + 1) * 4 + b) * 16 + h) * 2048 + blk * 128 - 128) * 128u);
+    d.uv = __builtin_amdgcn_readfirstlane((unsigned)(g * 2048 * 8192 + (b * 64 + blk * 4 - 4) * 65536 + h * 128 * 32) * 2u);
+    d.orow = __builtin_amdgcn_readfirstlane((unsigned)(((g * 4 + b) * 16 + h) * 2048 + blk * 128 + qw * 32));
+    return d;
+}
+__device__ __forceinline__ void attn_phase(const bf16* QK, const bf16* VT, bf16* OG, float* LSE, int bx, int G, int wave, int lane, LAS unsigned char* lds) {
+    const int q = lane & 31, hh = lane >> 5, grp = wave >> 2, qw = wave & 3;
     const int kperm = (q & 0x13) | ((q & 4) << 1) | ((q & 8) >> 1);
-    const unsigned lq = (unsigned)(q * 128 + 8 * hh) * 2u, lk = (unsigned)(kperm * 128 + 8 * hh) * 2u, lv = (unsigned)(q * 32 + 8 * hh) * 2u;
     const char* QKc = (const char*)QK; const char* VTc = (const char*)VT;
-    LAS bf16x8* qs = (LAS bf16x8*)(wl + lane * 16);
-    bf16x8 kf[8], vf[4][2], vn[4][2];
-#define ATT_LDKV(U, P, VD) do { const char* kp_ = QKc + ((U).uk + (unsigned)(P) * 256u + lk); const char* vp_ = VTc + ((U).uv + (unsigned)((P) >> 5) * 131072u + lv); \
-        _Pragma("unroll") for (int c = 0; c < 8; ++c) kf[c] = *(const bf16x8*)(kp_ + 32 * c); \
-        _Pragma("unroll") for (int db = 0; db < 4; ++db) { VD[db][0] = *(const bf16x8*)(vp_ + db * 2048); VD[db][1] = *(const bf16x8*)(vp_ + db * 2048 + 32); } } while (0)
-    for (int wu = gw; wu < 3 * 4096; wu += NGW) {
-        const AttnUnit u = attn_decode(wu);
-        { const char* qp_ = QKc + (u.uq + lq);
-#pragma unroll
-          for (int c = 0; c < 8; ++c) qs[c * 64] = *(const bf16x8*)(qp_ + 32 * c); }
-        ATT_LDKV(u, u.p0 + 32 * u.t0, vf);
+    LAS unsigned char* gl = lds + grp * (2 * ATT_BUF);
+    const int L2 = (qw * 64 + lane) * 2, L1 = qw * 64 + lane;
+    const unsigned kw0 = (unsigned)((L1 >> 3) * ATT_KP + (L1 & 7) * 16);
+    const unsigned vw0 = (unsigned)(ATT_KB + (L2 >> 2) * ATT_VP + (L2 & 3) * 16), vw1 = (unsigned)(ATT_KB + ((L2 + 1) >> 2) * ATT_VP + ((L2 + 1) & 3) * 16);
+    const unsigned kr = (unsigned)(kperm * ATT_KP + 8 * hh), vr = (unsigned)(ATT_KB + q * ATT_VP + 16 * hh);
+    const unsigned lqo = (unsigned)(q * 128 + 8 * hh);
+    int pi = bx; if (pi >= 1536) return;
+    v4u st[4][3]; long qf[8], qn[8];
+#define ATT_FETCH(P, J, D) do { const char* kp_ = QKc + ((P).uk + (unsigned)(J) * 4096u + (unsigned)L1 * 16u); const char* vp_ = VTc + ((P).uv + (unsigned)(J) * 131072u + (unsigned)L2 * 16u); \
+            D[0] = *(const v4u*)kp_; D[1] = *(const v4u*)vp_; D[2] = *(const v4u*)(vp_ + 16); } while (0)
+#define ATT_PARK(J, D) do { LAS unsigned char* wb_ = gl + ((J) & 1) * ATT_BUF; *(LAS v4u*)(wb_ + kw0) = D[0]; *(LAS v4u*)(wb_ + vw0) = D[1]; *(LAS v4u*)(wb_ + vw1) = D[2]; } while (0)
+#define ATT_LDQ(P, D) do { const char* qp_ = QKc + ((P).uq + lqo); _Pragma("unroll") for (int c = 0; c < 8; ++c) D[c] = *(const long*)(qp_ + 16 * c); } while (0)
+    AttPair cur = att_decode(pi, grp, qw);
+    ATT_LDQ(cur, qf);
+    ATT_FETCH(cur, cur.j0, st[0]); ATT_FETCH(cur, cur.j0 + 1, st[1]); ATT_FETCH(cur, cur.j0 + 2, st[2]); ATT_FETCH(cur, cur.j0 + 3, st[3]);
+    ATT_PARK(0, st[0]);
+    asm volatile("s_waitcnt lgkmcnt(0)\n\ts_barrier" ::: "memory");
+    for (;;) {
+        const bool has_next = pi + G < 1536;
+        AttPair nxt = cur; if (has_next) nxt = att_decode(pi + G, grp, qw);
+        const int j0 = cur.j0;
         f32x16 O[4];
 #pragma unroll
         for (int db = 0; db < 4; ++db)
 #pragma unroll
             for (int i = 0; i < 16; ++i) O[db][i] = 0.f;
         float m = -INFINITY, l = 0.f;
-        for (int t = u.t0; t < 5; ++t) {
-            const int p0 = u.p0 + 32 * t;
-            f32x16 S;
-#pragma unroll
-            for (int i = 0; i < 16; ++i) S[i] = 0.f;
-#pragma unroll
-            for (int c = 0; c < 8; ++c) { const bf16x8 qv = qs[c * 64]; S = MFMA32(kf[c], qv, S); }
-            __builtin_amdgcn_sched_barrier(0);
-            if (t < 4) { ATT_LDKV(u, p0 + 32, vn); }
-            __builtin_amdgcn_sched_barrier(0);
-            if (t == 0) {
-#pragma unroll
-                for (int i = 0; i < 16; ++i) { const int kt = 16 * (i >> 3) + 8 * hh + (i & 7); if (kt < q) S[i] = -INFINITY; }
+#pragma unroll
+        for (int j = 0; j < 8; ++j) {
+            if (j < 4 && cur.g == 2) continue;
+            if (j < 4) { if (j0 == 0) ATT_FETCH(cur, j + 4, st[j & 3]); }
+            else if (has_next) { ATT_FETCH(nxt, nxt.j0 + (j - 4), st[j & 3]); if (j == 4) ATT_LDQ(nxt, qn); }
+            const int t = j - qw;
+            if (j >= j0 && t >= 0 && t <= 4) {
+                const LAS unsigned char* rb = gl + (j & 1) * ATT_BUF;
+                f32x16 S;
+#pragma unroll
+                for (int i = 0; i < 16; ++i) S[i] = 0.f;
+                long kf[8]; bf16x8 vf[4][2];
+#pragma unroll
+                for (int c = 0; c < 8; ++c) kf[c] = *(const LAS long*)(rb + kr + 16 * c);
+#pragma unroll
+                for (int db = 0; db < 4; ++db) { vf[db][0] = *(const LAS bf16x8*)(rb + vr + db * 32 * ATT_VP); vf[db][1] = *(const LAS bf16x8*)(rb + vr + db * 32 * ATT_VP + 32); }
+                __builtin_amdgcn_sched_barrier(0);
+#pragma unroll
+                for (int c = 0; c < 8; ++c) S = __builtin_amdgcn_mfma_f32_32x32x16_fp8_fp8(kf[c], qf[c], S, 0, 0, 0);
+                if (t == 0) {
+#pragma unroll
+                    for (int i = 0; i < 16; ++i) { const int kt = 16 * (i >> 3) + 8 * hh + (i & 7); if (kt < q) S[i] = -INFINITY; }
+                }
+                if (t == 4) {
+#pragma unroll
+                    for (int i = 0; i < 16; ++i) { const int kt = 16 * (i >> 3) + 8 * hh + (i & 7); if (kt > q) S[i] = -INFINITY; }
+                }
+                float mx = S[0];
+#pragma unroll
+                for (int i = 1; i < 16; ++i) mx = fmaxf(mx, S[i]);
+                mx = fmaxf(mx, __shfl_xor(mx, 32)) * C2S;
+                if (__builtin_amdgcn_ballot_w64(mx > m + 8.0f) != 0ull) { const float mn = fmaxf(m, mx), alpha = __builtin_amdgcn_exp2f(m - mn); l *= alpha; m = mn;
+#pragma unroll
+                    for (int db = 0; db < 4; ++db)
+#pragma unroll
+                        for (int i = 0; i < 16; ++i) O[db][i] *= alpha; }
+                float rs = 0.f;
+#pragma unroll
+                for (int i = 0; i < 16; ++i) { S[i] = __builtin_amdgcn_exp2f(__builtin_fmaf(S[i], C2S, -m)); rs += S[i]; }
+                l += rs;
+                v4u w0, w1;
+                w0.x = pk2(S[0], S[1]); w0.y = pk2(S[2], S[3]); w0.z = pk2(S[4], S[5]); w0.w = pk2(S[6], S[7]);
+                w1.x = pk2(S[8], S[9]); w1.y = pk2(S[10], S[11]); w1.z = pk2(S[12], S[13]); w1.w = pk2(S[14], S[15]);
+                const bf16x8 ps0 = __builtin_bit_cast(bf16x8, w0), ps1 = __builtin_bit_cast(bf16x8, w1);
+#pragma unroll
+                for (int db = 0; db < 4; ++db) { O[db] = MFMA32(vf[db][0], ps0, O[db]); O[db] = MFMA32(vf[db][1], ps1, O[db]); }
             }
-            if (t == 4) {
-#pragma unroll
-                for (int i = 0; i < 16; ++i) { const int kt = 16 * (i >> 3) + 8 * hh + (i & 7); if (kt > q) S[i] = -INFINITY; }
-            }
-            float mx = S[0];
-#pragma unroll
-            for (int i = 1; i < 16; ++i) mx = fmaxf(mx, S[i]);
-            mx = fmaxf(mx, __shfl_xor(mx, 32));
-            const float mn = fmaxf(m, mx), alpha = __builtin_amdgcn_exp2f(m - mn);
-            float rs = 0.f;
-#pragma unroll
-            for (int i = 0; i < 16; ++i) { S[i] = __builtin_amdgcn_exp2f(S[i] - mn); rs += S[i]; }
-            l = l * alpha + rs; m = mn;
-#pragma unroll
-            for (int db = 0; db < 4; ++db)
-#pragma unroll
-                for (int i = 0; i < 16; ++i) O[db][i] *= alpha;
-            v4u w0, w1;
-            w0.x = pk2(S[0], S[1]); w0.y = pk2(S[2], S[3]); w0.z = pk2(S[4], S[5]); w0.w = pk2(S[6], S[7]);
-            w1.x = pk2(S[8], S[9]); w1.y = pk2(S[10], S[11]); w1.z = pk2(S[12], S[13]); w1.w = pk2(S[14], S[15]);
-            const bf16x8 ps0 = __builtin_bit_cast(bf16x8, w0), ps1 = __builtin_bit_cast(bf16x8, w1);
-#pragma unroll
-            for (int db = 0; db < 4; ++db) { O[db] = MFMA32(vf[db][0], ps0, O[db]); O[db] = MFMA32(vf[db][1], ps1, O[db]); }
-            __builtin_amdgcn_sched_barrier(0);
-            if (t < 4) {
-#pragma unroll
-                for (int db = 0; db < 4; ++db) { vf[db][0] = vn[db][0]; vf[db][1] = vn[db][1]; } }
+            if (j < 7) { if (j + 1 >= j0 + 1) ATT_PARK(j + 1, st[(j + 1) & 3]); }
+            else if (has_next) ATT_PARK(0, st[0]);
+            asm volatile("s_waitcnt lgkmcnt(0)\n\ts_barrier" ::: "memory");
         }
         l += __shfl_xor(l, 32);
         const float inv = 1.0f / l, lse2 = m + __builtin_amdgcn_logf(l);
-        bf16* op = OG + (size_t)(u.orow + q) * 128 + 4 * hh;
+        bf16* op = OG + (size_t)(cur.orow + q) * 128 + 4 * hh;
 #pragma unroll
         for (int db = 0; db < 4; ++db)
 #pragma unroll
             for (int i4 = 0; i4 < 4; ++i4) { v2u w; w.x = pk2(O[db][4 * i4] * inv, O[db][4 * i4 + 1] * inv); w.y = pk2(O[db][4 * i4 + 2] * inv, O[db][4 * i4 + 3] * inv);
                 *(v2u*)(op + db * 32 + 8 * i4) = w; }
-        if (hh == 0) LSE[u.orow + q] = lse2;
-    }
-#undef ATT_LDKV
+        if (hh == 0) LSE[cur.orow + q] = lse2;
+        if (!has_next) break;
+        cur = nxt; pi += G;
+#pragma unroll
+        for (int c = 0; c < 8; ++c) qf[c] = qn[c];
+    }
+#undef ATT_FETCH
+#undef ATT_PARK
+#undef ATT_LDQ
 }
 __device__ __forceinline__ void merge_phase(const bf16* OG, const float* LSE, const bf16* GATE, bf16* Y, int gw, int NGW, int lane) {
     for (int row = gw; row < MTOK; row += NGW) { const int b = row >> 11, s = row & 2047;
@@ -571,34 +679,44 @@
     for (int wu = gw; wu < 4096; wu += NGW) {
         const int cblk = wu & 3, g = (wu >> 2) & 15, chunk = (wu >> 6) & 15, b = wu >> 10;
         const int ch = g * 128 + cblk * 32 + r, tok0 = b * 2048 + chunk * 128;
+        v4u raw[8];
+#pragma unroll
+        for (int ks = 0; ks < 8; ++ks) raw[ks] = *(const v4u*)(VTB + (size_t)((tok0 + 16 * ks) >> 5) * 65536 + (size_t)ch * 32 + ((16 * ks) & 31) + 8 * hh);
+        v2u uu[4][4], zz[4][4]; float bs[4];
+        const size_t rowoff0 = (size_t)(tok0 + r) * 2048 + g * 128 + cblk * 32 + 4 * hh;
+#pragma unroll
+        for (int tb = 0; tb < 4; ++tb) { bs[tb] = BS[g * 128 + tb * 32 + r];
+#pragma unroll
+            for (int i4 = 0; i4 < 4; ++i4) { uu[tb][i4] = *(const v2u*)(U + rowoff0 + (size_t)tb * 32 * 2048 + 8 * i4); zz[tb][i4] = *(const v2u*)(ZS + rowoff0 + (size_t)tb * 32 * 2048 + 8 * i4); } }
         const float lng = LNG[ch], lnb = LNB[ch];
         bf16x8 af[8];
 #pragma unroll
-        for (int ks = 0; ks < 8; ++ks) { const int s0 = 16 * ks + 8 * hh;
-            const v4u raw = *(const v4u*)(VTB + (size_t)((tok0 + 16 * ks) >> 5) * 65536 + (size_t)ch * 32 + ((16 * ks) & 31) + 8 * hh);
-            const f32x4* st = (const f32x4*)(STATS + 2 * (size_t)(tok0 + s0));
-            v4u o;
-#pragma unroll
-            for (int k = 0; k < 4; ++k) { const f32x4 sv = st[k];
+        for (int ks = 0; ks < 8; ++ks) { v4u o; const f32x4* sp = (const f32x4*)(STATS + 2 * (size_t)(tok0 + 16 * ks + 8 * hh));
+#pragma unroll
+            for (int k = 0; k < 4; ++k) { const f32x4 sv = sp[k];
                 const float mu0 = sv.x * (1.0f / 2048), mu1 = sv.z * (1.0f / 2048);
-                const float a0 = lng / sqrtf(fmaxf(sv.y * (1.0f / 2048) - mu0 * mu0, 0.f) + LN_EPS), a1 = lng / sqrtf(fmaxf(sv.w * (1.0f / 2048) - mu1 * mu1, 0.f) + LN_EPS);
-                o[k] = pk2(bflo(raw[k]) * a0 + (lnb - mu0 * a0), bfhi(raw[k]) * a1 + (lnb - mu1 * a1)); }
+                const float a0 = lng * __builtin_amdgcn_rsqf(fmaxf(sv.y * (1.0f / 2048) - mu0 * mu0, 0.f) + LN_EPS), a1 = lng * __builtin_amdgcn_rsqf(fmaxf(sv.w * (1.0f / 2048) - mu1 * mu1, 0.f) + LN_EPS);
+                o[k] = pk2(bflo(raw[ks][k]) * a0 + (lnb - mu0 * a0), bfhi(raw[ks][k]) * a1 + (lnb - mu1 * a1)); }
             af[ks] = __builtin_bit_cast(bf16x8, o); }
+        bf16x8 wf[2][8];
+        { const bf16* wp = WM + (size_t)(g * 128 + r) * 128 + 8 * hh; wf[0][0] = *(const bf16x8*)wp; wf[0][1] = *(const bf16x8*)(wp + 16); }
 #pragma unroll
         for (int tb = 0; tb < 4; ++tb) {
             f32x16 D;
 #pragma unroll
             for (int i = 0; i < 16; ++i) D[i] = 0.f;
-            const bf16* wp = WM + (size_t)(g * 128 + tb * 32 + r) * 128 + 8 * hh;
-#pragma unroll
-            for (int ks = 0; ks < 2 * tb + 2; ++ks) { const bf16x8 bfr = *(const bf16x8*)(wp + 16 * ks); D = MFMA32(af[ks], bfr, D); }
-            const int t = tb * 32 + r; const float bs = BS[g * 128 + t];
-            const size_t rowoff = (size_t)(tok0 + t) * 2048 + g * 128 + cblk * 32 + 4 * hh;
-#pragma unroll
-            for (int i4 = 0; i4 < 4; ++i4) { const v2u uu = *(const v2u*)(U + rowoff + 8 * i4), zz = *(const v2u*)(ZS + rowoff + 8 * i4);
-                v2u w; w.x = pk2(bflo(uu.x) * (D[4 * i4] + bs) * bflo(zz.x), bfhi(uu.x) * (D[4 * i4 + 1] + bs) * bfhi(zz.x));
-                w.y = pk2(bflo(uu.y) * (D[4 * i4 + 2] + bs) * bflo(zz.y), bfhi(uu.y) * (D[4 * i4 + 3] + bs) * bfhi(zz.y));
-                *(v2u*)(Y + rowoff + 8 * i4) = w; }
+#pragma unroll
+            for (int ks = 0; ks < 2 * tb + 2; ++ks) D = MFMA32(af[ks], wf[tb & 1][ks], D);
+            __builtin_amdgcn_sched_barrier(0);
+            if (tb < 3) { const bf16* wp = WM + (size_t)(g * 128 + (tb + 1) * 32 + r) * 128 + 8 * hh;
+#pragma unroll
+                for (int ks = 0; ks < 2 * tb + 4; ++ks) wf[(tb + 1) & 1][ks] = *(const bf16x8*)(wp + 16 * ks); }
+            __builtin_amdgcn_sched_barrier(0);
+#pragma unroll
+            for (int i4 = 0; i4 < 4; ++i4) { const v2u u4 = uu[tb][i4], z4 = zz[tb][i4];
+                v2u w; w.x = pk2(bflo(u4.x) * (D[4 * i4] + bs[tb]) * bflo(z4.x), bfhi(u4.x) * (D[4 * i4 + 1] + bs[tb]) * bfhi(z4.x));
+                w.y = pk2(bflo(u4.y) * (D[4 * i4 + 2] + bs[tb]) * bflo(z4.y), bfhi(u4.y) * (D[4 * i4 + 3] + bs[tb]) * bfhi(z4.y));
+                *(v2u*)(Y + rowoff0 + (size_t)tb * 32 * 2048 + 8 * i4) = w; }
         }
     }
 }
@@ -606,17 +724,20 @@
 constexpr int N_PHASES = 19;
 __global__ void __launch_bounds__(NTHR) trunk_fwd(Args args) {
     extern __shared__ __attribute__((aligned(16))) unsigned char lds[];
-    const int tid = threadIdx.x, lane = tid & 63, wave = __builtin_amdgcn_readfirstlane(tid >> 6);
+    const int wave = __builtin_amdgcn_readfirstlane(threadIdx.x >> 6);
+#define tid (wave * 64 + lane_id())
+#define lane lane_id()
     const int G = gridDim.x, bx = blockIdx.x;
     const int gw = bx * NWAVES + wave, NGW = G * NWAVES;
     unsigned char* ws = args.ws;
-    bf16* WAin = (bf16*)(ws + WS_WAIN); bf16* WAout = (bf16*)(ws + WS_WAOUT); bf16* WBin = (bf16*)(ws + WS_WBIN); bf16* WBout = (bf16*)(ws + WS_WBOUT); bf16* WM = (bf16*)(ws + WS_WM);
-    float* COS = (float*)(ws + WS_COS); float* SIN = (float*)(ws + WS_SIN); float* STATS = (float*)(ws + WS_STATS); float* LSE = (float*)(ws + WS_LSE);
-    float* X = (float*)(ws + WS_X); bf16* XN = (bf16*)(ws + WS_XN); bf16* QK = (bf16*)(ws + WS_QK); bf16* VT = (bf16*)(ws + WS_VT); bf16* GATE = (bf16*)(ws + WS_GATE);
-    bf16* OG = (bf16*)(ws + WS_OG); bf16* Y = (bf16*)(ws + WS_Y);
-    bf16* U = OG; bf16* ZS = OG + (size_t)MTOK * 2048;
-    const int lo = args.ph_lo, hi = args.ph_hi;
+#define WS_PTRS __attribute__((address_space(1))) unsigned char* wg_ = (__attribute__((address_space(1))) unsigned char*)ws; asm volatile("" : "+s"(wg_)); unsigned char* wl_ = (unsigned char*)wg_;     \
+    bf16* WAin = (bf16*)(wl_ + WS_WAIN); bf16* WAout = (bf16*)(wl_ + WS_WAOUT); bf16* WBin = (bf16*)(wl_ + WS_WBIN); bf16* WBout = (bf16*)(wl_ + WS_WBOUT); bf16* WM = (bf16*)(wl_ + WS_WM); float* COS = (float*)(wl_ + WS_COS); float* SIN = (float*)(wl_ + WS_SIN); float* STATS = (float*)(wl_ + WS_STATS); float* LSE = (float*)(wl_ + WS_LSE); float* X = (float*)(wl_ + WS_X); bf16* XN = (bf16*)(wl_ + WS_XN); bf16* QK = (bf16*)(wl_ + WS_QK); bf16* VT = (bf16*)(wl_ + WS_VT); bf16* GATE = (bf16*)(wl_ + WS_GATE); bf16* OG = (bf16*)(wl_ + WS_OG); bf16* Y = (bf16*)(wl_ + WS_Y); bf16* U = OG; bf16* ZS = OG + (size_t)MTOK * 2048; unsigned char* XN8 = wl_ + WS_XN8; float* RSS = (float*)(wl_ + WS_RSS); (void)RSS; (void)WAin; (void)WAout; (void)WBin; (void)WBout; (void)WM; (void)COS; (void)SIN; (void)STATS; (void)LSE; (void)X; (void)XN; (void)QK; (void)VT; (void)GATE; (void)OG; (void)Y; (void)U; (void)ZS; (void)XN8;
+    const int lo = args.ph_lo, hi = args.ph_hi; (void)lo; (void)hi;
+#if MK_PER_PHASE
 #define IN(k) (lo <= (k) && (k) < hi)
+#else
+#define IN(k) true
+#endif
     volatile LAS unsigned* MISC = (volatile LAS unsigned*)((LAS unsigned char*)lds + 131072 + 320);
     if (tid < 32) MISC[tid] = 0u;
     unsigned* barw = (unsigned*)(ws + WS_BAR);
@@ -624,21 +745,25 @@
     if (bx == 0) for (int i = tid; i < XCD_BAR_WORDS; i += NTHR) __hip_atomic_store(barw + i, 0u, __ATOMIC_RELAXED, __HIP_MEMORY_SCOPE_AGENT);
 #endif
     __syncthreads();
-    XcdBarrier xbar; xbar.bar = barw; xbar.x = 0; xbar.st = MISC + 8;
+    XcdBarrier xbar; xbar.w = wave; xbar.bar = barw; xbar.x = 0; xbar.st = MISC + 8;
 #if MK_PER_PHASE
 #define SEAM(k) do { } while (0)
 #else
 #define SEAM(k) do { if (IN(k) && IN((k) + 1)) xcd_barrier(xbar); } while (0)
 #endif
-    if (IN(0)) {
+    if (IN(0)) { WS_PTRS
         LAS float* scr = (LAS float*)((LAS unsigned char*)lds + wave * 16384);
         constexpr int I_AIN = 32 * (A_IN / 32), I_SQ = 32 * (DM / 32), I_BIN = 32 * (B_IN / 32);
         constexpr int NITEMS = 2 * (I_AIN + I_SQ + I_BIN + I_SQ);
         for (int it = gw; it < NITEMS; it += NGW) {
             int r = it; const int j = r / (NITEMS / 2); r -= j * (NITEMS / 2);
             if (r < I_AIN) { const int nblk = A_IN / 32, kb = r / nblk, nb = r % nblk, sb = (nb * 32) / 2048;
-                const int db = sb == 9 ? 6 : ((sb % 3) == 2 ? 7 + sb / 3 : 2 * (sb / 3) + (sb % 3));
-                p0_transpose_item_f8(args.a_w_in + (size_t)j * DM * A_IN, DM, A_IN, (unsigned char*)WAin + (size_t)j * A_IN * DM, (db - sb) * 2048, scr, kb, nb, lane); continue; } r -= I_AIN;
+                unsigned char* W8 = (unsigned char*)WAin + (size_t)j * A_IN * DM * 2; bf16* W16 = (bf16*)(W8 + 48 * MiB);
+                const float* src = args.a_w_in + (size_t)j * DM * A_IN;
+                if (sb < 9 && (sb % 3) < 2) p0_transpose_item_f8(src, DM, A_IN, W8, (2 * (sb / 3) + (sb % 3) - sb) * 2048, scr, kb, nb, lane);
+                else if (A_VG_FP8 && !(A_GATE_BF16 && sb == 9)) p0_transpose_item_f8(src, DM, A_IN, W8, ((sb == 9 ? 6 : 7 + sb / 3) - sb) * 2048, scr, kb, nb, lane);
+                else p0_transpose_item(src, DM, A_IN, W16, ((sb == 9 ? 0 : 1 + sb / 3) - sb) * 2048, scr, kb, nb, lane);
+                continue; } r -= I_AIN;
             if (r < I_SQ) { p0_transpose_item(args.a_w_out + (size_t)j * DM * DM, DM, DM, WAout + (size_t)j * DM * DM, 0, scr, r / (DM / 32), r % (DM / 32), lane); continue; } r -= I_SQ;
             if (r < I_BIN) { const int nblk = B_IN / 32, kb = r / nblk, nb = r % nblk, sb = (nb * 32) / 2048;
                 const int db = sb == 0 ? 0 : (sb == 1 ? 2 : 1);
@@ -651,54 +776,75 @@
         for (int i = gt; i < MTOK * 16; i += NGT) { const int tok = i >> 4, f = i & 15; const double rev = (double)args.pos[tok] * args.invf[f]; const float fr = (float)(rev - floor(rev));
             COS[i] = __builtin_amdgcn_cosf(fr); SIN[i] = __builtin_amdgcn_sinf(fr); }
         for (int i = gt; i < 2 * MTOK * 2; i += NGT) STATS[i] = 0.f;
-        for (int m = gw; m < MTOK; m += NGW) rms_row<2>(args.x + (size_t)m * DM, args.a_norm_g, (unsigned char*)XN + (size_t)m * DM, lane);
+        for (int i = gt; i < 4 * MTOK; i += NGT) RSS[i] = i < MTOK ? 2048.0f * (1.0f - 1e-6f) : 0.f;
+        for (int m = gw; m < MTOK; m += NGW) rms_row<(!A_VG_FP8 || A_GATE_BF16), false, true>(args.x + (size_t)m * DM, args.a_norm_g, XN + (size_t)m * DM, nullptr, XN8 + (size_t)m * DM, lane);
     }
 #if !MK_PER_PHASE
     cg::this_grid().sync();
-    xbar = xcd_barrier_post(barw, MISC + 8);
+    xbar = xcd_barrier_post(barw, MISC + 8, wave);
 #endif
     for (int rep = 0; rep < 2; ++rep) {
         const int P = 1 + 9 * rep;
-        if (IN(P)) {
-            const unsigned char* W = (const unsigned char*)WAin + (size_t)rep * A_IN * DM;
-            { pg8::Gemm g{XN, (const bf16*)W, MTOK, NA1, DM, 1}; pg8::StaticOrder S; S.init(MTOK, NA1, G, bx); pg8::EpiA1 E{QK, GATE, COS, SIN, 1.0f / W8_SCALE};
-              pg8::gemm_phase<pg8::EpiA1, pg8::StaticOrder, true, true, true>((LAS unsigned char*)lds, g, S, E); }
-            for (int grp = 0; grp < 3; ++grp) {
-                pg8::Gemm g{(const bf16*)(W + (size_t)(NA1 + grp * 2048) * DM), XN, 2048, MTOK, DM, 1 << (2 * grp)}; pg8::StaticOrder S; S.init(2048, MTOK, G, bx);
-                pg8::EpiPlain E{VT + (size_t)grp * 2048 * 8192, 1.0f / W8_SCALE};
-                pg8::gemm_phase<pg8::EpiPlain, pg8::StaticOrder, true, true, true>((LAS unsigned char*)lds, g, S, E); }
+        if (IN(P)) { WS_PTRS
+            const char* W8 = (const char*)WAin + (size_t)rep * A_IN * DM * 2;
+            const float* rssA = RSS + (size_t)(2 * rep) * MTOK;
+            const pg8::EpiA1 e1{QK, GATE, COS, SIN, 1.0f / W8_SCALE, 0, rssA};
+#if A_VG_FP8 && A_GATE_BF16
+            { pg8::MultiOrder S{{(const char*)XN8, W8, 32, 48, 1}, {W8 + (size_t)14336 * DM, (const char*)XN8, 8, 32, 1}, {W8 + (size_t)16384 * DM, (const char*)XN8, 8, 32, 4},
+                                {W8 + (size_t)18432 * DM, (const char*)XN8, 8, 32, 16}, 4, launder_s(G), launder_s(bx), DM};
+              pg8::EpiAllA E{e1, pg8::EpiPlain{VT, 1.0f / W8_SCALE, rssA, 0}, 1};
+              pg8::gemm_phase<pg8::EpiAllA, pg8::MultiOrder, true, true, true>((LAS unsigned char*)lds, DM, S, E, wave); }
+            { const char* W16 = W8 + 48 * MiB;
+              pg8::MultiOrder S{{(const char*)XN, W16, 32, 8, 1}, {nullptr, nullptr, 0, 0, 1}, {nullptr, nullptr, 0, 0, 1}, {nullptr, nullptr, 0, 0, 1}, 1, launder_s(G), launder_s(bx), DM * 2};
+              const pg8::EpiA1 eg{QK, GATE, COS, SIN, 1.0f, 48, rssA};
+              pg8::gemm_phase<pg8::EpiA1, pg8::MultiOrder, true, true, false>((LAS unsigned char*)lds, DM, S, eg, wave); }
+#elif A_VG_FP8
+            pg8::MultiOrder S{{(const char*)XN8, W8, 32, 56, 1}, {W8 + (size_t)14336 * DM, (const char*)XN8, 8, 32, 1}, {W8 + (size_t)16384 * DM, (const char*)XN8, 8, 32, 4},
+                              {W8 + (size_t)18432 * DM, (const char*)XN8, 8, 32, 16}, 4, launder_s(G), launder_s(bx), DM};
+            pg8::EpiAllA E{e1, pg8::EpiPlain{VT, 1.0f / W8_SCALE, rssA, 0}, 1};
+            pg8::gemm_phase<pg8::EpiAllA, pg8::MultiOrder, true, true, true>((LAS unsigned char*)lds, DM, S, E, wave);
+#else
+            { pg8::MultiOrder S{{(const char*)XN8, W8, 32, 48, 1}, {nullptr, nullptr, 0, 0, 1}, {nullptr, nullptr, 0, 0, 1}, {nullptr, nullptr, 0, 0, 1}, 1, launder_s(G), launder_s(bx), DM};
+              pg8::gemm_phase<pg8::EpiA1, pg8::MultiOrder, true, true, true>((LAS unsigned char*)lds, DM, S, e1, wave); }
+            { const char* W16 = W8 + 48 * MiB;
+              pg8::MultiOrder S{{(const char*)XN, W16, 32, 8, 1}, {W16 + (size_t)2048 * DM * 2, (const char*)XN, 8, 32, 1}, {W16 + (size_t)4096 * DM * 2, (const char*)XN, 8, 32, 4},
+                                {W16 + (size_t)6144 * DM * 2, (const char*)XN, 8, 32, 16}, 4, launder_s(G), launder_s(bx), DM * 2};
+              pg8::EpiAllA E{pg8::EpiA1{QK, GATE, COS, SIN, 1.0f, 48, rssA}, pg8::EpiPlain{VT, 1.0f, rssA, 0}, 1};
+              pg8::gemm_phase<pg8::EpiAllA, pg8::MultiOrder, true, true, false>((LAS unsigned char*)lds, DM, S, E, wave); }
+#endif
         }
         SEAM(P);
-        if (IN(P + 1)) attn_phase(QK, VT, OG, LSE, gw, NGW, launder(lane), (LAS unsigned char*)lds + wave * 16384);
+        if (IN(P + 1)) { WS_PTRS attn_phase(QK, VT, OG, LSE, bx, G, wave, launder(lane), (LAS unsigned char*)lds); }
         SEAM(P + 1);
-        if (IN(P + 2)) merge_phase(OG, LSE, GATE, Y, gw, NGW, launder(lane));
+        if (IN(P + 2)) { WS_PTRS merge_phase(OG, LSE, GATE, Y, gw, NGW, launder(lane)); }
         SEAM(P + 2);
-        if (IN(P + 3)) { pg8::Gemm g{Y, WAout + (size_t)rep * DM * DM, MTOK, DM, DM, 1}; pg8::StaticOrder S; S.init(MTOK, DM, G, bx); pg8::EpiOut E{rep == 0 ? args.x : X, X};
-            pg8::gemm_phase<pg8::EpiOut, pg8::StaticOrder, true, true>((LAS unsigned char*)lds, g, S, E); }
+        if (IN(P + 3)) { WS_PTRS pg8::MultiOrder S{{(const char*)Y, (const char*)(WAout + (size_t)rep * DM * DM), 32, 8, 1}, {nullptr, nullptr, 0, 0, 1}, {nullptr, nullptr, 0, 0, 1}, {nullptr, nullptr, 0, 0, 1}, 1, launder_s(G), launder_s(bx), DM * 2};
+            pg8::EpiOut E{rep == 0 ? args.x : X, X, args.b_norm_g + (size_t)rep * DM, XN, nullptr, RSS + (size_t)(2 * rep + 1) * MTOK};
+            pg8::gemm_phase<pg8::EpiOut, pg8::MultiOrder, true, true>((LAS unsigned char*)lds, DM, S, E, wave); }
         SEAM(P + 3);
-        if (IN(P + 4)) { const int ln = launder(lane); const float* gn = args.b_norm_g + (size_t)rep * DM; for (int m = gw; m < MTOK; m += NGW) rms_row<0>(X + (size_t)m * DM, gn, XN + (size_t)m * DM, ln); }
-        SEAM(P + 4);
-        if (IN(P + 5)) {
-            const bf16* W = WBin + (size_t)rep * B_IN * DM;
-            { pg8::Gemm g{XN, W, MTOK, 4096, DM, 1}; pg8::StaticOrder S; S.init(MTOK, 4096, G, bx); pg8::EpiB1 E{U, ZS};
-              pg8::gemm_phase<pg8::EpiB1, pg8::StaticOrder, true, true>((LAS unsigned char*)lds, g, S, E); }
-            { pg8::Gemm g{W + (size_t)4096 * DM, XN, 2048, MTOK, DM, 1}; pg8::StaticOrder S; S.init(2048, MTOK, G, bx); pg8::EpiB2 E{VT, STATS + (size_t)rep * MTOK * 2};
-              pg8::gemm_phase<pg8::EpiB2, pg8::StaticOrder, true, true>((LAS unsigned char*)lds, g, S, E); }
+        if (IN(P + 5)) { WS_PTRS
+            const char* W = (const char*)(WBin + (size_t)rep * B_IN * DM);
+            pg8::MultiOrder S{{(const char*)XN, W, 32, 16, 1}, {W + (size_t)4096 * DM * 2, (const char*)XN, 8, 32, 1}, {nullptr, nullptr, 0, 0, 1}, {nullptr, nullptr, 0, 0, 1}, 2, launder_s(G), launder_s(bx), DM * 2};
+            const float* rssB = RSS + (size_t)(2 * rep + 1) * MTOK;
+            pg8::EpiAllB E{pg8::EpiB1{U, ZS, rssB}, pg8::EpiB2{VT, STATS + (size_t)rep * MTOK * 2, rssB}};
+            pg8::gemm_phase<pg8::EpiAllB, pg8::MultiOrder, true, true>((LAS unsigned char*)lds, DM, S, E, wave);
         }
         SEAM(P + 5);
-        if (IN(P + 6)) sgu_phase(VT, STATS + (size_t)rep * MTOK * 2, args.b_ln_g + (size_t)rep * DM, args.b_ln_b + (size_t)rep * DM, WM + (size_t)rep * 16 * 128 * 128, args.b_b_s + (size_t)rep * 16 * 128, U, ZS, Y, gw, NGW, launder(lane));
+        if (IN(P + 6)) { WS_PTRS sgu_phase(VT, STATS + (size_t)rep * MTOK * 2, args.b_ln_g + (size_t)rep * DM, args.b_ln_b + (size_t)rep * DM, WM + (size_t)rep * 16 * 128 * 128, args.b_b_s + (size_t)rep * 16 * 128, U, ZS, Y, gw, NGW, launder(lane)); }
         SEAM(P + 6);
-        if (IN(P + 7)) { pg8::Gemm g{Y, WBout + (size_t)rep * DM * DM, MTOK, DM, DM, 1}; pg8::StaticOrder S; S.init(MTOK, DM, G, bx); pg8::EpiOut E{X, X};
-            pg8::gemm_phase<pg8::EpiOut, pg8::StaticOrder, true, true>((LAS unsigned char*)lds, g, S, E); }
-        SEAM(P + 7);
-        if (IN(P + 8)) { const int ln = launder(lane);
-            if (rep == 0) { const float* gn = args.a_norm_g + DM; for (int m = gw; m < MTOK; m += NGW) rms_row<2>(X + (size_t)m * DM, gn, (unsigned char*)XN + (size_t)m * DM, ln); }
-            else { for (int m = gw; m < MTOK; m += NGW) rms_row<1>(X + (size_t)m * DM, args.final_g, args.out + (size_t)m * DM, ln); }
+        if (IN(P + 7)) { WS_PTRS pg8::MultiOrder S{{(const char*)Y, (const char*)(WBout + (size_t)rep * DM * DM), 32, 8, 1}, {nullptr, nullptr, 0, 0, 1}, {nullptr, nullptr, 0, 0, 1}, {nullptr, nullptr, 0, 0, 1}, 1, launder_s(G), launder_s(bx), DM * 2};
+            pg8::EpiOut E{X, X, rep == 0 ? args.a_norm_g + DM : nullptr, XN, XN8, RSS + (size_t)2 * MTOK};
+            pg8::gemm_phase<pg8::EpiOut, pg8::MultiOrder, true, true>((LAS unsigned char*)lds, DM, S, E, wave); }
+        if (rep == 1) SEAM(P + 7);
+        if (IN(P + 8)) { WS_PTRS const int ln = launder(lane);
+            if (rep == 1) { for (int m = gw; m < MTOK; m += NGW) rms_row<false, true, false>(X + (size_t)m * DM, args.final_g, nullptr, args.out + (size_t)m * DM, nullptr, ln); }
         }
         if (rep == 0) SEAM(P + 8);
     }
 #undef IN
 #undef SEAM
+#undef tid
+#undef lane
 }
 
 extern "C" void kernel_launch(void* const* d_in, const int* in_sizes, int n_in, void* d_out, int out_size, void* d_ws, size_t ws_size, hipStream_t stream) {
```

Measured after the change: 2.024 ms. 1.07x faster.
